# Kernel optimization log

Hardware: AMD Instinct MI355X
Metric: run time of the kernel (lower is better)

Reference implementation:

```python
"""Hybrid diffusion / flow-matching backbone: DEPTH post-norm (DeepNorm) layers of parallel head groups.

Each layer: adaLN-modulated non-affine LayerNorm of the stream -> ONE combined input projection whose
columns are partitioned among three token mixers (windowed GQA attention with per-head sink logits and
2-D axial rotary; FNet-style 2-D Fourier mixing per channel group; chunked gMLP spatial gating) ->
concatenation over head groups -> ONE output projection -> gated DeepNorm post-LN residual; then an
adaLN-modulated SwiGLU FFN with the same post-LN residual. Context tokens form an un-noised prefix that
shares all layer weights, is modulated by c_ctx, and reads only context tokens; latent tokens read their
latent window plus all context keys in one softmax.

Inputs:  x (BATCH, SEQ, D_MODEL), c (BATCH, D_MODEL), ctx (BATCH, CTX_LEN, D_MODEL), c_ctx (D_MODEL,),
         plus per-layer parameters stacked on a leading DEPTH axis.
Output:  latent stream (BATCH, SEQ, D_MODEL).
"""
import jax, jax.numpy as jnp
from jax import lax

D_MODEL = 1024
BATCH = 1
SEQ = 16384
DEPTH = 2

GRID_W = 64
CTX_LEN = 256
HEAD_DIM = 64
ATTN_HEADS = 8
KV_HEADS = 2
GQA_GROUP = ATTN_HEADS // KV_HEADS
WINDOW = 128
BLOCK = 128
N_BAND = 2 * WINDOW // BLOCK + 1
ROPE_BASE = 10000.0
AXIS_DIM = HEAD_DIM // 2
F_GROUPS = 4
F_DIM = 64
C_HEADS = 4
C_DIM = 64
CHUNK = 128
D_FF = -(-8 * D_MODEL // (3 * 256)) * 256

ATTN_W = ATTN_HEADS * HEAD_DIM
KV_W = KV_HEADS * HEAD_DIM
F_W = F_GROUPS * F_DIM
C_W = C_HEADS * C_DIM
D_MIX = ATTN_W + F_W + C_W
D_IN = ATTN_W + 2 * KV_W + F_W + 2 * C_W
SPLITS = (ATTN_W, ATTN_W + KV_W, ATTN_W + 2 * KV_W, ATTN_W + 2 * KV_W + F_W,
          ATTN_W + 2 * KV_W + F_W + C_W)
ALPHA = (2 * DEPTH) ** 0.25
BETA = (8 * DEPTH) ** -0.25
LN_EPS = 1e-6


def _ln(x):
    xf = x.astype(jnp.float32)
    mu = jnp.mean(xf, axis=-1, keepdims=True)
    var = jnp.mean(jnp.square(xf - mu), axis=-1, keepdims=True)
    return ((xf - mu) * lax.rsqrt(var + LN_EPS)).astype(x.dtype)


def _ln_affine(x, g, b):
    return _ln(x) * g + b


def _ada(cvec, w, b):
    m = (jax.nn.silu(cvec) @ w + b)[:, None, :]
    return jnp.split(m, 6, axis=-1)


def _modulate(x, shift, scale):
    return _ln(x) * (1.0 + scale) + shift


def _post_norm(x, y, gate, g, b):
    return _ln_affine(ALPHA * x + gate * y, g, b)


def _axial_rope_tables(n):
    rows = n // GRID_W
    row = jnp.repeat(jnp.arange(rows), GRID_W).astype(jnp.float32)
    col = jnp.tile(jnp.arange(GRID_W), rows).astype(jnp.float32)
    freqs = ROPE_BASE ** (-jnp.arange(0, AXIS_DIM, 2, dtype=jnp.float32) / AXIS_DIM)
    ang_r = row[:, None] * freqs
    ang_c = col[:, None] * freqs
    return (jnp.cos(ang_r), jnp.sin(ang_r), jnp.cos(ang_c), jnp.sin(ang_c))


def _rotate(x, cos, sin):
    x1, x2 = jnp.split(x, 2, axis=-1)
    cos = cos[None, :, None, :].astype(x.dtype)
    sin = sin[None, :, None, :].astype(x.dtype)
    return jnp.concatenate([x1 * cos - x2 * sin, x1 * sin + x2 * cos], axis=-1)


def _apply_axial_rope(x, rope):
    cr, sr, cc, sc = rope
    return jnp.concatenate([_rotate(x[..., :AXIS_DIM], cr, sr),
                            _rotate(x[..., AXIS_DIM:], cc, sc)], axis=-1)


def _band(t):
    B, N = t.shape[0], t.shape[1]
    nb = N // BLOCK
    tp = jnp.pad(t, ((0, 0), (WINDOW, WINDOW), (0, 0), (0, 0)))
    views = [tp[:, i * BLOCK: i * BLOCK + N].reshape(B, nb, BLOCK, KV_HEADS, HEAD_DIM)
             for i in range(N_BAND)]
    return jnp.concatenate(views, axis=2)


def _window_attention(q, k, v, kc, vc, sink):
    B, N = q.shape[0], q.shape[1]
    nb = N // BLOCK
    nw = N_BAND * BLOCK
    qb = q.reshape(B, nb, BLOCK, KV_HEADS, GQA_GROUP, HEAD_DIM) * (HEAD_DIM ** -0.5)
    kb, vb = _band(k), _band(v)
    s_win = jnp.einsum('bnqkgd,bnjkd->bkgnqj', qb, kb).astype(jnp.float32)
    q_idx = jnp.arange(BLOCK)[:, None]
    j_idx = jnp.arange(nw)[None, :]
    key_pos = jnp.arange(nb)[:, None, None] * BLOCK + j_idx[None] - WINDOW
    mask = (jnp.abs(j_idx - WINDOW - q_idx) <= WINDOW)[None] & (key_pos >= 0) & (key_pos < N)
    s_win = jnp.where(mask, s_win, -jnp.inf)
    s_ctx = jnp.einsum('bnqkgd,blkd->bkgnql', qb, kc).astype(jnp.float32)
    s_sink = jnp.broadcast_to(sink.astype(jnp.float32).reshape(1, KV_HEADS, GQA_GROUP, 1, 1, 1),
                              s_win.shape[:-1] + (1,))
    p = jax.nn.softmax(jnp.concatenate([s_win, s_ctx, s_sink], axis=-1), axis=-1).astype(v.dtype)
    L = kc.shape[1]
    o = (jnp.einsum('bkgnqj,bnjkd->bnqkgd', p[..., :nw], vb)
         + jnp.einsum('bkgnql,blkd->bnqkgd', p[..., nw:nw + L], vc))
    return o.reshape(B, N, ATTN_W)


def _context_attention(qc, kc, vc, sink):
    B, L = qc.shape[0], qc.shape[1]
    qg = qc.reshape(B, L, KV_HEADS, GQA_GROUP, HEAD_DIM) * (HEAD_DIM ** -0.5)
    s = jnp.einsum('blkgd,bmkd->bkglm', qg, kc).astype(jnp.float32)
    s_sink = jnp.broadcast_to(sink.astype(jnp.float32).reshape(1, KV_HEADS, GQA_GROUP, 1, 1),
                              s.shape[:-1] + (1,))
    p = jax.nn.softmax(jnp.concatenate([s, s_sink], axis=-1), axis=-1).astype(vc.dtype)
    o = jnp.einsum('bkglm,bmkd->blkgd', p[..., :L], vc)
    return o.reshape(B, L, ATTN_W)


def _fourier_mix(f, w_f, b_f):
    B, N = f.shape[0], f.shape[1]
    g = f.reshape(B, N, F_GROUPS, F_DIM).astype(jnp.float32)
    z = jnp.fft.fft2(g, axes=(1, 3), norm='ortho').real.astype(f.dtype)
    y = jnp.einsum('bngc,gcd->bngd', z, w_f) + b_f
    return y.reshape(B, N, F_W)


def _spatial_gating(u, v, ln_g, ln_b, w_s, b_s):
    B, N = u.shape[0], u.shape[1]
    nc = N // CHUNK
    u = jax.nn.gelu(u).reshape(B, nc, CHUNK, C_HEADS, C_DIM)
    v = _ln_affine(jax.nn.gelu(v).reshape(B, nc, CHUNK, C_HEADS, C_DIM), ln_g, ln_b)
    vs = jnp.einsum('hpq,bcqhd->bcphd', w_s, v) + b_s.T[:, :, None]
    return (u * vs).reshape(B, N, C_W)


def _split_heads(q, k, v):
    B, N = q.shape[0], q.shape[1]
    return (q.reshape(B, N, ATTN_HEADS, HEAD_DIM), k.reshape(B, N, KV_HEADS, HEAD_DIM),
            v.reshape(B, N, KV_HEADS, HEAD_DIM))


def _swiglu(h, w1, w2):
    a, b = jnp.split(h @ w1, 2, axis=-1)
    return (jax.nn.silu(a) * b) @ w2


def _layer(x, xc, c, c_ctx, rope, w_ada, b_ada, w_in, w_out, attn_sink, w_fourier, b_fourier,
           sgu_ln_g, sgu_ln_b, w_spatial, b_spatial, ln1_g, ln1_b, w_ffn_in, w_ffn_out,
           ln2_g, ln2_b, last):
    sh_m, sc_m, g_m, sh_f, sc_f, g_f = _ada(c, w_ada, b_ada)
    csh_m, csc_m, cg_m, csh_f, csc_f, cg_f = _ada(c_ctx[None], w_ada, b_ada)
    B, L = xc.shape[0], xc.shape[1]

    hc = _modulate(xc, csh_m, csc_m)
    if last:
        kc, vc = jnp.split(hc @ w_in[:, SPLITS[0]:SPLITS[2]], 2, axis=-1)
        kc = kc.reshape(B, L, KV_HEADS, HEAD_DIM)
        vc = vc.reshape(B, L, KV_HEADS, HEAD_DIM)
        xc_new = xc
    else:
        qc, kc, vc, fc, uc, gc = jnp.split(hc @ w_in, SPLITS, axis=-1)
        qc, kc, vc = _split_heads(qc, kc, vc)
        oc = jnp.concatenate([_context_attention(qc, kc, vc, attn_sink),
                              _fourier_mix(fc, w_fourier, b_fourier),
                              _spatial_gating(uc, gc, sgu_ln_g, sgu_ln_b, w_spatial, b_spatial)],
                             axis=-1)
        xc_new = _post_norm(xc, oc @ w_out, cg_m, ln1_g, ln1_b)
        xc_new = _post_norm(xc_new, _swiglu(_modulate(xc_new, csh_f, csc_f), w_ffn_in, w_ffn_out),
                            cg_f, ln2_g, ln2_b)

    h = _modulate(x, sh_m, sc_m)
    q, k, v, f, u, g = jnp.split(h @ w_in, SPLITS, axis=-1)
    q, k, v = _split_heads(q, k, v)
    q = _apply_axial_rope(q, rope)
    k = _apply_axial_rope(k, rope)
    o = jnp.concatenate([_window_attention(q, k, v, kc, vc, attn_sink),
                         _fourier_mix(f, w_fourier, b_fourier),
                         _spatial_gating(u, g, sgu_ln_g, sgu_ln_b, w_spatial, b_spatial)], axis=-1)
    x = _post_norm(x, o @ w_out, g_m, ln1_g, ln1_b)
    x = _post_norm(x, _swiglu(_modulate(x, sh_f, sc_f), w_ffn_in, w_ffn_out), g_f, ln2_g, ln2_b)
    return x, xc_new


def setup_inputs(seed: int = 0) -> dict:
    key = jax.random.key(seed)
    ks = jax.random.split(key, 24)

    def nrm(k, shape, scale):
        return jax.random.normal(k, shape, jnp.float32) * scale

    return {
        'x': nrm(ks[0], (BATCH, SEQ, D_MODEL), 1.0),
        'c': nrm(ks[1], (BATCH, D_MODEL), 1.0),
        'ctx': nrm(ks[2], (BATCH, CTX_LEN, D_MODEL), 1.0),
        'c_ctx': nrm(ks[3], (D_MODEL,), 1.0),
        'w_ada': nrm(ks[4], (DEPTH, D_MODEL, 6 * D_MODEL), 0.5 * D_MODEL ** -0.5),
        'b_ada': nrm(ks[5], (DEPTH, 6 * D_MODEL), 0.01),
        'w_in': nrm(ks[6], (DEPTH, D_MODEL, D_IN), D_MODEL ** -0.5),
        'w_out': nrm(ks[7], (DEPTH, D_MIX, D_MODEL), BETA * D_MIX ** -0.5),
        'attn_sink': nrm(ks[8], (DEPTH, ATTN_HEADS), 1.0),
        'w_fourier': nrm(ks[9], (DEPTH, F_GROUPS, F_DIM, F_DIM), F_DIM ** -0.5),
        'b_fourier': nrm(ks[10], (DEPTH, F_GROUPS, F_DIM), 0.01),
        'sgu_ln_g': 1.0 + nrm(ks[11], (DEPTH, C_HEADS, C_DIM), 0.01),
        'sgu_ln_b': nrm(ks[12], (DEPTH, C_HEADS, C_DIM), 0.01),
        'w_spatial': nrm(ks[13], (DEPTH, C_HEADS, CHUNK, CHUNK), CHUNK ** -0.5),
        'b_spatial': 1.0 + nrm(ks[14], (DEPTH, C_HEADS, CHUNK), 0.01),
        'ln1_g': 1.0 + nrm(ks[15], (DEPTH, D_MODEL), 0.01),
        'ln1_b': nrm(ks[16], (DEPTH, D_MODEL), 0.01),
        'w_ffn_in': nrm(ks[17], (DEPTH, D_MODEL, 2 * D_FF), D_MODEL ** -0.5),
        'w_ffn_out': nrm(ks[18], (DEPTH, D_FF, D_MODEL), BETA * D_FF ** -0.5),
        'ln2_g': 1.0 + nrm(ks[19], (DEPTH, D_MODEL), 0.01),
        'ln2_b': nrm(ks[20], (DEPTH, D_MODEL), 0.01),
    }


def reference(x, c, ctx, c_ctx, w_ada, b_ada, w_in, w_out, attn_sink, w_fourier, b_fourier,
              sgu_ln_g, sgu_ln_b, w_spatial, b_spatial, ln1_g, ln1_b, w_ffn_in, w_ffn_out,
              ln2_g, ln2_b):
    rope = _axial_rope_tables(x.shape[1])
    xc = ctx
    for l in range(DEPTH):
        x, xc = _layer(x, xc, c, c_ctx, rope, w_ada[l], b_ada[l], w_in[l], w_out[l], attn_sink[l],
                       w_fourier[l], b_fourier[l], sgu_ln_g[l], sgu_ln_b[l], w_spatial[l],
                       b_spatial[l], ln1_g[l], ln1_b[l], w_ffn_in[l], w_ffn_out[l], ln2_g[l],
                       ln2_b[l], l == DEPTH - 1)
    return x
```

## Files before the change

kernel.hip:

```cpp
#include <hip/hip_runtime.h>
#include <hip/hip_cooperative_groups.h>
#include <cstdio>
#include <cstdint>
#define LAS __attribute__((address_space(3)))
namespace pg8 {
#define PG8_LAS __attribute__((address_space(3)))
typedef unsigned short bf16_t;
typedef short bf16x8 __attribute__((ext_vector_type(8)));
typedef float f32x4 __attribute__((ext_vector_type(4)));
typedef unsigned u32x4 __attribute__((ext_vector_type(4)));
constexpr int BM = 256, BK = 64, HALF = 128, HTB = HALF * BK * 2  , STAGE_BYTES = 8 * HTB, NXCD = 8, WGM = 8;

__host__ __device__ __forceinline__ int lds_byte(int r, int c) { const int st = (r >> 4) * 2 + (c >> 5), rr = r & 15, cc = c & 31, ob = rr * 64 + cc * 2; return st * 1024 + (ob ^ (((ob >> 9) & 1) << 5)); }
__host__ __device__ __forceinline__ void stage_rc(int b, int& R, int& C) { const int st = b / 1024, sb = b % 1024, swz = sb ^ (((sb >> 9) & 1) << 5); R = (st >> 1) * 16 + swz / 64; C = (st & 1) * 32 + (swz % 64) / 2; }
__host__ __device__ __forceinline__ int perm32(int rho) { const int n = rho >> 4, i = rho & 15; return 8 * (i >> 2) + 4 * n + (i & 3); }

struct Unit { int pm, pn; };
struct Gemm { const bf16_t* A; const bf16_t* Bt; int M, N, K; };

struct StaticOrder {
    int nM, nN, nwg, G, c;
    __host__ __device__ void init(int M, int N, int G_, int c_) { nM = M / BM; nN = N / BM; nwg = nM * nN; G = G_; c = c_; }
    __host__ __device__ bool next(int i, Unit& u) const {
        const long L = (long)i * G + c; if (L >= nwg) return false;
        int wgid = (int)L; { const int q = nwg / NXCD, r = nwg % NXCD, xcd = wgid % NXCD, off = wgid / NXCD; wgid = (xcd < r ? xcd * (q + 1) : r * (q + 1) + (xcd - r) * q) + off; }
        const int nig = WGM * nN, gid = wgid / nig, fm = gid * WGM, gsz = (nM - fm) < WGM ? (nM - fm) : WGM;
        u.pm = fm + ((wgid % nig) % gsz); u.pn = (wgid % nig) / gsz; return true;
    }
    __device__ __forceinline__ void a_ready(const Unit&) const {}
    __device__ __forceinline__ void done(const Unit&) const {}
};

__device__ __forceinline__ unsigned cvt_pk_bf16(float lo, float hi) { unsigned r; asm volatile("v_cvt_pk_bf16_f32 %0, %1, %2" : "=v"(r) : "v"(lo), "v"(hi)); return r; }
typedef float f32x2 __attribute__((ext_vector_type(2)));
template <class Epi, class Sched, bool ALIGN_EPI = false, bool SP2 = false>
__device__ __forceinline__ void gemm_phase(PG8_LAS unsigned char* lds, const Gemm g, const Sched& S, const Epi& E) {
    const int tid = threadIdx.x, wid = __builtin_amdgcn_readfirstlane(tid >> 6), lane = tid & 63, wr = wid >> 2, wc = wid & 3, fr = lane & 15, fq = lane >> 4;
    const int K = g.K, nt = K / BK;
    unsigned voffA[2], voffB[2];
#pragma unroll
    for (int i = 0; i < 2; ++i) { int R, C; stage_rc(tid * 16 + i * 8192, R, C); const int Rb = Epi::PERM ? ((R & ~31) + perm32(R & 31)) : R;
        voffA[i] = (unsigned)(R * K + C) * 2u; voffB[i] = (unsigned)(Rb * K + C) * 2u; }
    const size_t kstep = (size_t)(BK * 2);
    const size_t hstep = (size_t)HALF * K * 2;
    const size_t tstep = 2 * hstep;
    const unsigned ldsw = (unsigned)wid * 1024u;
    const int aoff = lds_byte(wr * 64 + fr, fq * 8), boff = lds_byte(wc * 32 + fr, fq * 8);
#define PG8_SA(b, h) (((b) * 2 + (h)) * HTB)
#define PG8_SB(b, h) ((4 + (b) * 2 + (h)) * HTB)
#define PG8_STAGE(bufoff, gbase, voff) do { _Pragma("unroll") for (int _i = 0; _i < 2; ++_i) \
        __builtin_amdgcn_global_load_lds((const unsigned*)((const char*)(gbase) + (voff)[_i]), (PG8_LAS unsigned*)(lds + (bufoff) + ldsw + _i * 8192), 16, 0, 0); } while (0)
#define PG8_LDA(dst, b, h) do { _Pragma("unroll") for (int m = 0; m < 4; ++m) _Pragma("unroll") for (int k = 0; k < 2; ++k) dst[m][k] = *(const PG8_LAS bf16x8*)(lds + PG8_SA(b, h) + aoff + m * 2048 + k * 1024); } while (0)
#define PG8_LDB(dst, b, h) do { _Pragma("unroll") for (int n = 0; n < 2; ++n) _Pragma("unroll") for (int k = 0; k < 2; ++k) dst[n][k] = *(const PG8_LAS bf16x8*)(lds + PG8_SB(b, h) + boff + n * 2048 + k * 1024); } while (0)
#define PG8_MMA(ai, bj, At, Bt) do { __builtin_amdgcn_s_setprio(1); _Pragma("unroll") for (int m = 0; m < 4; ++m) _Pragma("unroll") for (int n = 0; n < 2; ++n) _Pragma("unroll") for (int k = 0; k < 2; ++k) \
        acc[ai][bj][m][n] = __builtin_amdgcn_mfma_f32_16x16x32_bf16(Bt[n][k], At[m][k], acc[ai][bj][m][n], 0, 0, 0); __builtin_amdgcn_s_setprio(0); } while (0)
#define PG8_WAIT_V(n) asm volatile("s_waitcnt vmcnt(" #n ")" ::: "memory")
#define PG8_WAIT_L(n) asm volatile("s_waitcnt lgkmcnt(" #n ")" ::: "memory")
#define PG8_BAR __builtin_amdgcn_s_barrier()
#define PG8_SCHED __builtin_amdgcn_sched_barrier(0)
    Unit cur, nxt; int ui = 0;
    if (!S.next(0, cur)) return;
    f32x4 acc[2][2][4][2];
#pragma unroll
    for (int a = 0; a < 2; ++a)
#pragma unroll
        for (int b = 0; b < 2; ++b)
#pragma unroll
            for (int m = 0; m < 4; ++m)
#pragma unroll
                for (int n = 0; n < 2; ++n) acc[a][b][m][n] = (f32x4){0.f, 0.f, 0.f, 0.f};
    bf16x8 At[4][2], B0[2][2], B1[2][2];
    const char* cA = (const char*)g.A + (size_t)cur.pm * tstep; const char* cB = (const char*)g.Bt + (size_t)cur.pn * tstep;
    S.a_ready(cur);
    if constexpr (SP2) {
        PG8_STAGE(PG8_SB(0, 0), cB, voffB); PG8_STAGE(PG8_SB(0, 1), cB + hstep, voffB); PG8_STAGE(PG8_SA(0, 0), cA, voffA); PG8_STAGE(PG8_SA(0, 1), cA + hstep, voffA);
        if (wr == 1) PG8_BAR;
        PG8_WAIT_V(2); PG8_BAR;
        PG8_STAGE(PG8_SB(1, 0), cB + kstep, voffB); PG8_STAGE(PG8_SA(1, 0), cA + kstep, voffA); PG8_STAGE(PG8_SB(1, 1), cB + hstep + kstep, voffB);
        PG8_WAIT_V(6); PG8_BAR;
    } else {
        PG8_STAGE(PG8_SB(0, 0), cB, voffB); PG8_STAGE(PG8_SA(0, 0), cA, voffA); PG8_STAGE(PG8_SB(0, 1), cB + hstep, voffB); PG8_STAGE(PG8_SA(0, 1), cA + hstep, voffA);
        if (wr == 1) PG8_BAR;
        PG8_WAIT_V(4); PG8_BAR;
        PG8_STAGE(PG8_SB(1, 0), cB + kstep, voffB); PG8_STAGE(PG8_SA(1, 0), cA + kstep, voffA); PG8_STAGE(PG8_SB(1, 1), cB + hstep + kstep, voffB);
        PG8_WAIT_V(6); PG8_BAR;
    }
    for (;;) {
        const bool has_next = S.next(ui + 1, nxt);
        const char* nA = has_next ? (const char*)g.A + (size_t)nxt.pm * tstep : cA; const char* nB = has_next ? (const char*)g.Bt + (size_t)nxt.pn * tstep : cB;
        for (int t = 0; t < nt; t += 2) {
            const bool last = (t == nt - 2);
            const char* a1 = cA + (size_t)(t + 1) * kstep;
            const char* a2 = last ? nA : cA + (size_t)(t + 2) * kstep; const char* b2 = last ? nB : cB + (size_t)(t + 2) * kstep;
            const char* a3 = a2 + kstep; const char* b3 = b2 + kstep;
            if (last && has_next) S.a_ready(nxt);
            if constexpr (SP2) {
            PG8_LDB(B0, 0, 0); PG8_LDB(B1, 0, 1); PG8_SCHED; PG8_LDA(At, 0, 0); PG8_STAGE(PG8_SA(1, 1), a1 + hstep, voffA);
            PG8_WAIT_V(8); PG8_WAIT_L(0); PG8_BAR; PG8_MMA(0, 0, At, B0); PG8_MMA(0, 1, At, B1); PG8_BAR; PG8_SCHED;
            PG8_LDA(At, 0, 1); PG8_STAGE(PG8_SB(0, 0), b2, voffB); PG8_STAGE(PG8_SB(0, 1), b2 + hstep, voffB); PG8_STAGE(PG8_SA(0, 0), a2, voffA);
            PG8_WAIT_V(8); PG8_WAIT_L(0); PG8_BAR; PG8_MMA(1, 0, At, B0); PG8_MMA(1, 1, At, B1); PG8_BAR; PG8_SCHED;
            PG8_LDB(B0, 1, 0); PG8_LDB(B1, 1, 1); PG8_SCHED; PG8_LDA(At, 1, 0); PG8_STAGE(PG8_SA(0, 1), a2 + hstep, voffA);
            PG8_WAIT_V(8); PG8_WAIT_L(0); PG8_BAR; PG8_MMA(0, 0, At, B0); PG8_MMA(0, 1, At, B1); PG8_BAR; PG8_SCHED;
            PG8_LDA(At, 1, 1); PG8_STAGE(PG8_SB(1, 0), b3, voffB); PG8_STAGE(PG8_SB(1, 1), b3 + hstep, voffB); PG8_STAGE(PG8_SA(1, 0), a3, voffA);
            PG8_WAIT_V(8); PG8_WAIT_L(0); PG8_BAR; PG8_MMA(1, 0, At, B0); PG8_MMA(1, 1, At, B1); PG8_BAR; PG8_SCHED;
            } else {
            PG8_LDB(B0, 0, 0); PG8_SCHED; PG8_LDA(At, 0, 0); PG8_STAGE(PG8_SA(1, 1), a1 + hstep, voffA);
            PG8_WAIT_L(8); PG8_BAR; PG8_WAIT_L(0); PG8_MMA(0, 0, At, B0); PG8_BAR; PG8_SCHED;
            PG8_LDB(B1, 0, 1); PG8_STAGE(PG8_SB(0, 0), b2, voffB);
            PG8_BAR; PG8_WAIT_L(0); PG8_MMA(0, 1, At, B1); PG8_BAR;
            PG8_LDA(At, 0, 1); PG8_STAGE(PG8_SA(0, 0), a2, voffA);
            PG8_BAR; PG8_WAIT_L(0); PG8_MMA(1, 0, At, B0); PG8_BAR; PG8_SCHED;
            PG8_STAGE(PG8_SB(0, 1), b2 + hstep, voffB);
            PG8_WAIT_V(6); PG8_BAR; PG8_MMA(1, 1, At, B1); PG8_BAR;
            PG8_LDB(B0, 1, 0); PG8_SCHED; PG8_LDA(At, 1, 0); PG8_STAGE(PG8_SA(0, 1), a2 + hstep, voffA);
            PG8_WAIT_L(8); PG8_BAR; PG8_WAIT_L(0); PG8_MMA(0, 0, At, B0); PG8_BAR; PG8_SCHED;
            PG8_LDB(B1, 1, 1); PG8_STAGE(PG8_SB(1, 0), b3, voffB);
            PG8_BAR; PG8_WAIT_L(0); PG8_MMA(0, 1, At, B1); PG8_BAR;
            PG8_LDA(At, 1, 1); PG8_STAGE(PG8_SA(1, 0), a3, voffA);
            PG8_BAR; PG8_WAIT_L(0); PG8_MMA(1, 0, At, B0); PG8_BAR; PG8_SCHED;
            PG8_STAGE(PG8_SB(1, 1), b3 + hstep, voffB);
            PG8_WAIT_V(6); PG8_BAR; PG8_MMA(1, 1, At, B1); PG8_BAR;
            }
        }
        if constexpr (ALIGN_EPI) { if (wr == 0) PG8_BAR; }
        if constexpr (!Epi::AFTER_DRAIN) { E(acc, cur, wr, wc, fr, fq); S.done(cur); }
        if (!has_next) break;
#pragma unroll
        for (int a = 0; a < 2; ++a)
#pragma unroll
            for (int b = 0; b < 2; ++b)
#pragma unroll
                for (int m = 0; m < 4; ++m)
#pragma unroll
                    for (int n = 0; n < 2; ++n) acc[a][b][m][n] = (f32x4){0.f, 0.f, 0.f, 0.f};
        cur = nxt; cA = nA; cB = nB; ++ui;
        if constexpr (ALIGN_EPI) { if (wr == 1) PG8_BAR; }
    }
    PG8_WAIT_V(0);
    if constexpr (!ALIGN_EPI) { if (wr == 0) PG8_BAR; }
    PG8_BAR;
    if constexpr (Epi::AFTER_DRAIN) { E.fused(acc, cur, wr, wc, fr, fq, lds, wid, lane); S.done(cur); }
#undef PG8_SA
#undef PG8_SB
#undef PG8_STAGE
#undef PG8_LDA
#undef PG8_LDB
#undef PG8_MMA
#undef PG8_WAIT_V
#undef PG8_WAIT_L
#undef PG8_BAR
#undef PG8_SCHED
}
}

namespace pg8 {
__device__ __forceinline__ float fast_sigmoid(float z) { return __builtin_amdgcn_rcpf(1.0f + __builtin_amdgcn_exp2f(-1.44269504089f * z)); }
__device__ __forceinline__ float gelu_tanh(float x) { const float z = 1.5957691216f * (x + 0.044715f * x * x * x); return x * fast_sigmoid(z); }
__device__ __forceinline__ float silu_f(float x) { return x * fast_sigmoid(x); }
typedef unsigned u32x2 __attribute__((ext_vector_type(2)));

struct EpiIn {
    static constexpr bool PERM = false, AFTER_DRAIN = false;
    bf16_t* Q; const float* rope;
    static constexpr size_t OK_ = (size_t)16640 * 512, OV_ = OK_ + (size_t)16640 * 128, OF_ = OV_ + (size_t)16640 * 128, OU_ = OF_ + (size_t)16640 * 256;
    __device__ __forceinline__ void operator()(const f32x4 (&acc)[2][2][4][2], const Unit& u, int wr, int wc, int fr, int fq) const {
        const int pn = u.pn;
        const int rbase = u.pm * BM + wr * 64 + fr;
        if (pn <= 2) {
#pragma unroll
            for (int ai = 0; ai < 2; ++ai)
#pragma unroll
                for (int m = 0; m < 4; ++m) {
                    const int row = rbase + ai * HALF + m * 16;
                    const bool latent = row < 16384;
                    const int pos = latent ? ((wc & 1) ? (row & 63) : (row >> 6)) : 0;
                    const f32x4 cs = *(const f32x4*)(rope + pos * 16 + 4 * fq);
                    const f32x4 sn = *(const f32x4*)(rope + 4096 + pos * 16 + 4 * fq);
#pragma unroll
                    for (int bj = 0; bj < 2; ++bj) {
                        const f32x4 x1 = acc[ai][bj][m][0], x2 = acc[ai][bj][m][1];
                        f32x4 o1 = x1, o2 = x2;
                        const bool isv = (pn == 2 && bj == 1);
                        if (!isv && latent) { o1 = x1 * cs - x2 * sn; o2 = x1 * sn + x2 * cs; }
                        bf16_t* dst;
                        if (pn < 2) { o1 = o1 * 0.18033688011f; o2 = o2 * 0.18033688011f; dst = Q + (size_t)row * 512 + pn * 256 + bj * HALF + wc * 32 + 4 * fq; }
                        else dst = Q + (bj == 0 ? OK_ : OV_) + (size_t)row * 128 + wc * 32 + 4 * fq;
                        u32x2 w0, w1; w0.x = cvt_pk_bf16(o1[0], o1[1]); w0.y = cvt_pk_bf16(o1[2], o1[3]); w1.x = cvt_pk_bf16(o2[0], o2[1]); w1.y = cvt_pk_bf16(o2[2], o2[3]);
                        *(u32x2*)dst = w0; *(u32x2*)(dst + 16) = w1;
                    }
                }
        } else {
            bf16_t* dstb = Q + OF_ + (size_t)(pn - 3) * ((size_t)16640 * 256);
            const bool act = pn >= 4;
#pragma unroll
            for (int ai = 0; ai < 2; ++ai)
#pragma unroll
                for (int m = 0; m < 4; ++m) {
                    const int row = rbase + ai * HALF + m * 16;
#pragma unroll
                    for (int bj = 0; bj < 2; ++bj)
#pragma unroll
                        for (int n = 0; n < 2; ++n) {
                            f32x4 v = acc[ai][bj][m][n];
                            if (act) { v[0] = gelu_tanh(v[0]); v[1] = gelu_tanh(v[1]); v[2] = gelu_tanh(v[2]); v[3] = gelu_tanh(v[3]); }
                            u32x2 w; w.x = cvt_pk_bf16(v[0], v[1]); w.y = cvt_pk_bf16(v[2], v[3]);
                            *(u32x2*)(dstb + (size_t)row * 256 + bj * HALF + wc * 32 + 16 * n + 4 * fq) = w;
                        }
                }
        }
    }
};

struct EpiSwiglu {
    static constexpr bool PERM = true, AFTER_DRAIN = false;
    bf16_t* O; int ldc;
    __device__ __forceinline__ void operator()(const f32x4 (&acc)[2][2][4][2], const Unit& u, int wr, int wc, int fr, int fq) const {
        const int row0 = u.pm * BM + wr * 64 + fr, col0 = u.pn * HALF + wc * 32 + 8 * fq;
#pragma unroll
        for (int ai = 0; ai < 2; ++ai)
#pragma unroll
            for (int m = 0; m < 4; ++m) {
                bf16_t* rowp = O + (size_t)(row0 + ai * HALF + m * 16) * ldc + col0;
                f32x4 h0, h1;
#pragma unroll
                for (int j = 0; j < 4; ++j) { h0[j] = silu_f(acc[ai][0][m][0][j]) * acc[ai][1][m][0][j]; h1[j] = silu_f(acc[ai][0][m][1][j]) * acc[ai][1][m][1][j]; }
                u32x4 w; w.x = cvt_pk_bf16(h0[0], h0[1]); w.y = cvt_pk_bf16(h0[2], h0[3]); w.z = cvt_pk_bf16(h1[0], h1[1]); w.w = cvt_pk_bf16(h1[2], h1[3]);
                *(u32x4*)rowp = w;
            }
    }
};

struct EpiRes {
    static constexpr bool PERM = false, AFTER_DRAIN = false;
    const float* res; float* out; const float* gate; const float* res_c; float* out_c; const float* gate_c; float alpha;
    __device__ __forceinline__ void operator()(const f32x4 (&acc)[2][2][4][2], const Unit& u, int wr, int wc, int fr, int fq) const {
        const bool isc = (u.pm == 64);
        const float* rp = isc ? res_c : res; float* op = isc ? out_c : out; const float* gp = isc ? gate_c : gate;
        const int row0 = (isc ? 0 : u.pm * BM) + wr * 64 + fr, col0 = u.pn * BM + wc * 32 + 4 * fq;
        f32x4 gv[2][2];
#pragma unroll
        for (int bj = 0; bj < 2; ++bj)
#pragma unroll
            for (int n = 0; n < 2; ++n) gv[bj][n] = *(const f32x4*)(gp + col0 + bj * HALF + n * 16);
#pragma unroll
        for (int ai = 0; ai < 2; ++ai)
#pragma unroll
            for (int m = 0; m < 4; ++m) {
                const size_t off = (size_t)(row0 + ai * HALF + m * 16) * 1024 + col0;
#pragma unroll
                for (int bj = 0; bj < 2; ++bj)
#pragma unroll
                    for (int n = 0; n < 2; ++n) {
                        const f32x4 r = *(const f32x4*)(rp + off + bj * HALF + n * 16);
                        *(f32x4*)(op + off + bj * HALF + n * 16) = r * alpha + gv[bj][n] * acc[ai][bj][m][n];
                    }
            }
    }
};

struct OrderX {
    StaticOrder so; int extra, xpn;
    __device__ void init(int M, int N, int G, int c, int extra_, int xpn_) { so.init(M, N, G, c); extra = extra_; xpn = xpn_; }
    __device__ bool next(int i, Unit& u) const {
        if (so.next(i, u)) return true;
        const long L = (long)i * so.G + so.c;
        if (extra && L == so.nwg) { u.pm = 64; u.pn = xpn; return true; }
        return false;
    }
    __device__ __forceinline__ void a_ready(const Unit&) const {}
    __device__ __forceinline__ void done(const Unit&) const {}
};
}

namespace cg = cooperative_groups;
typedef unsigned short bf16;
typedef short bf16x8 __attribute__((ext_vector_type(8)));
typedef short s16x4 __attribute__((ext_vector_type(4)));
typedef float f32x4 __attribute__((ext_vector_type(4)));
typedef unsigned u32x4 __attribute__((ext_vector_type(4)));
typedef unsigned u32x2 __attribute__((ext_vector_type(2)));
#define MFMA16(a, b, c) __builtin_amdgcn_mfma_f32_16x16x32_bf16((a), (b), (c), 0, 0, 0)

constexpr int NTOK = 16384, NCTX = 256, MROWS = NTOK + NCTX, DM = 1024, DFF = 2816, DIN = 1536;
constexpr float ALPHA_DN = 1.41421356237f, LN_EPS = 1e-6f, LOG2E = 1.44269504089f;
constexpr size_t MiB = 1u << 20;
constexpr size_t WS_W1 = 1 * MiB;
constexpr size_t WS_W2 = WS_W1 + 65536;
constexpr size_t WS_WC = WS_W2 + 131072;
constexpr size_t WS_ROPE = WS_WC + 262144;
constexpr size_t WS_TW = WS_ROPE + 32768;
constexpr size_t WS_WS = WS_TW + 131072;
constexpr size_t WS_WFC = WS_WS + 262144;
constexpr size_t WS_MOD = 3 * MiB;
constexpr size_t WS_WIN = 4 * MiB, WS_WOUT = 10 * MiB, WS_WF1 = 14 * MiB, WS_WF2 = 36 * MiB, WS_XC = 47 * MiB, WS_H = 48 * MiB, WS_ACT = 81 * MiB;
constexpr size_t WS_Q = WS_ACT, WS_K = WS_Q + (size_t)MROWS * 512 * 2, WS_V = WS_K + (size_t)MROWS * 128 * 2, WS_F = WS_V + (size_t)MROWS * 128 * 2,
                 WS_U = WS_F + (size_t)MROWS * 256 * 2, WS_G = WS_U + (size_t)MROWS * 256 * 2, WS_O = WS_G + (size_t)MROWS * 256 * 2,
                 WS_Y = WS_O + (size_t)MROWS * 1024 * 2, WS_YEND = WS_Y + (size_t)128 * 128 * 2 * 256 * 2;
constexpr size_t WS_HMID = WS_ACT, WS_END = 200 * MiB;
static_assert(WS_WFC + 262144 <= WS_MOD && WS_YEND <= WS_END && WS_HMID + (size_t)MROWS * DFF * 2 <= WS_END && WS_H + (size_t)MROWS * DM * 2 <= WS_ACT, "ws map");
constexpr int LDS_BYTES = 147456;

__device__ __forceinline__ unsigned f2bf(float f) { unsigned u = __builtin_bit_cast(unsigned, f); return (u + 0x7fffu + ((u >> 16) & 1u)) >> 16; }
__device__ __forceinline__ unsigned pk2(float lo, float hi) { return f2bf(lo) | (f2bf(hi) << 16); }
__device__ __forceinline__ float bf2f(unsigned short b) { return __builtin_bit_cast(float, (unsigned)b << 16); }
__device__ __forceinline__ float wave_sum(float v) {
#pragma unroll
    for (int o = 1; o < 64; o <<= 1) v += __shfl_xor(v, o);
    return v;
}

typedef short v4i16_t __attribute__((ext_vector_type(4)));
__device__ __forceinline__ s16x4 tr16(const LAS bf16* p) { return __builtin_bit_cast(s16x4, __builtin_amdgcn_ds_read_tr16_b64_v4i16((LAS v4i16_t*)p)); }
__device__ __forceinline__ bf16x8 tr16x2(const LAS bf16* p, int hi_off) { const s16x4 lo = tr16(p), hi = tr16(p + hi_off); return __builtin_shufflevector(lo, hi, 0, 1, 2, 3, 4, 5, 6, 7); }
struct Params { const float* in[21]; float* out; unsigned char* ws; };
typedef const __attribute__((address_space(4))) Params* KP;
__device__ __forceinline__ KP kparams() { KP k = (KP)__builtin_amdgcn_kernarg_segment_ptr(); asm volatile("" : "+s"(k)); return k; }
enum { I_X = 0, I_C, I_CTX, I_CCTX, I_WADA, I_BADA, I_WIN, I_WOUT, I_SINK, I_WFOUR, I_BFOUR, I_SLNG, I_SLNB, I_WSP, I_BSP, I_LN1G, I_LN1B, I_WF1, I_WF2, I_LN2G, I_LN2B };

__device__ __forceinline__ void transpose_item(const float* W, int K, int N, bf16* WT, int mode, LAS float* scr, int item, int lane) {
    const int nblk = N / 32, kb = item / nblk, nb = item % nblk, k0 = 64 * kb, n0 = 32 * nb;
    int r0 = n0;
    if (mode == 1) { r0 = (n0 < DFF) ? (256 * (n0 / 128) + (n0 % 128)) : (256 * ((n0 - DFF) / 128) + 128 + ((n0 - DFF) % 128)); }
#pragma unroll 8
    for (int i = 0; i < 32; ++i) { const int kk = 2 * i + (lane >> 5); scr[kk * 33 + (lane & 31)] = W[(size_t)(k0 + kk) * N + n0 + (lane & 31)]; }
    asm volatile("s_waitcnt lgkmcnt(0)" ::: "memory");
    const int c = lane & 7;
#pragma unroll
    for (int j = 0; j < 4; ++j) { const int n = (lane >> 3) + 8 * j; const LAS float* s = scr + (8 * c) * 33 + n;
        u32x4 o; o.x = pk2(s[0 * 33], s[1 * 33]); o.y = pk2(s[2 * 33], s[3 * 33]); o.z = pk2(s[4 * 33], s[5 * 33]); o.w = pk2(s[6 * 33], s[7 * 33]);
        *(u32x4*)(WT + (size_t)(r0 + n) * K + k0 + 8 * c) = o; }
    asm volatile("s_waitcnt lgkmcnt(0)" ::: "memory");
}

__device__ __forceinline__ void ada_item(LAS unsigned char* lds, KP p, int item) {
    LAS float* sc = (LAS float*)lds;
    LAS float* red = sc + 2048;
    const int tid = threadIdx.x, lane = tid & 63, w = tid >> 6;
    const int l = item / 96, j = item % 96;
    __syncthreads();
    for (int i = tid; i < 2048; i += 512) { const float v = (i < 1024) ? p->in[I_C][i] : p->in[I_CCTX][i - 1024]; sc[i] = v / (1.0f + __expf(-v)); }
    __syncthreads();
    const float* W = p->in[I_WADA] + (size_t)l * 1024 * 6144 + 64 * j + lane;
    float a0 = 0.f, a1 = 0.f;
#pragma unroll 8
    for (int k = 128 * w; k < 128 * w + 128; ++k) { const float wv = W[(size_t)k * 6144]; a0 += sc[k] * wv; a1 += sc[1024 + k] * wv; }
    red[(w * 2 + 0) * 64 + lane] = a0; red[(w * 2 + 1) * 64 + lane] = a1;
    __syncthreads();
    if (tid < 128) {
        const int v = tid >> 6; float s = 0.f;
#pragma unroll
        for (int ww = 0; ww < 8; ++ww) s += red[(ww * 2 + v) * 64 + lane];
        s += p->in[I_BADA][l * 6144 + 64 * j + lane];
        ((float*)(p->ws + WS_MOD))[(l * 2 + v) * 6144 + 64 * j + lane] = s;
    }
}

__device__ __forceinline__ void tables(KP p, int gtid, int gthreads) {
    bf16* W1 = (bf16*)(p->ws + WS_W1); bf16* W2 = (bf16*)(p->ws + WS_W2); bf16* WC = (bf16*)(p->ws + WS_WC);
    float* ROPE = (float*)(p->ws + WS_ROPE); float* TW = (float*)(p->ws + WS_TW); bf16* WSb = (bf16*)(p->ws + WS_WS); bf16* WFC = (bf16*)(p->ws + WS_WFC);
    for (int i = gtid; i < 256 * 128; i += gthreads) { const int row = i >> 7, n1 = i & 127, part = row >> 7, k1 = row & 127; const float s = sinpif((float)((k1 * n1) & 127) * (1.0f / 64.0f)), c = cospif((float)((k1 * n1) & 127) * (1.0f / 64.0f)); W1[i] = (bf16)f2bf(part ? -s : c); }
    for (int i = gtid; i < 256 * 256; i += gthreads) { const int row = i >> 8, kap = i & 255, pp = row >> 7, k2 = row & 127, part = kap >> 7, n2 = kap & 127; const float s = sinpif((float)((k2 * n2) & 127) * (1.0f / 64.0f)), c = cospif((float)((k2 * n2) & 127) * (1.0f / 64.0f));
        const float v = (pp == 0) ? (part == 0 ? c : s) : (part == 0 ? -s : c); W2[i] = (bf16)f2bf(v); }
    for (int i = gtid; i < 512 * 256; i += gthreads) { const int row = i >> 8, n = i & 255, part = row >> 8, k = row & 255; const float s = sinpif((float)((k * n) & 255) * (1.0f / 128.0f)), c = cospif((float)((k * n) & 255) * (1.0f / 128.0f)); WC[i] = (bf16)f2bf(part ? -s : c); }
    for (int i = gtid; i < 256 * 16; i += gthreads) { const int pos = i >> 4, fi = i & 15; const float fr = powf(10000.0f, -(float)(2 * fi) / 32.0f); const float ang = (float)pos * fr; ROPE[i] = cosf(ang); ROPE[4096 + i] = sinf(ang); }
    for (int i = gtid; i < 16384; i += gthreads) { const float s = sinpif((float)i * (1.0f / 8192.0f)), c = cospif((float)i * (1.0f / 8192.0f)); TW[2 * i] = c; TW[2 * i + 1] = s; }
    for (int i = gtid; i < 2 * 4 * 128 * 128; i += gthreads) WSb[i] = (bf16)f2bf(p->in[I_WSP][i]);
    for (int i = gtid; i < 2 * 2 * 4 * 64 * 128; i += gthreads) {
        const int K = i & 127, d = (i >> 7) & 63, g = (i >> 13) & 3, v = (i >> 15) & 1, l = i >> 16, part = K >> 6, cc = K & 63;
        const float* wf = p->in[I_WFOUR] + ((size_t)(l * 4 + g) * 64) * 64 + d; float acc = 0.f;
        for (int m = 0; m < 64; ++m) { const float s = sinpif((float)((m * cc) & 63) * (1.0f / 32.0f)), c = cospif((float)((m * cc) & 63) * (1.0f / 32.0f)); acc += (part ? s : c) * wf[m * 64]; }
        WFC[i] = (bf16)f2bf(acc * (v ? (1.0f / 128.0f) : (1.0f / 1024.0f)));
    }
}

__device__ __forceinline__ void ln_row(const float* in, float* out, const float* ga, const float* be, bf16* hrow, const float* sh, const float* sc, int lane) {
    f32x4 v[4];
#pragma unroll
    for (int j = 0; j < 4; ++j) v[j] = ((const f32x4*)in)[lane + 64 * j];
    if (ga) {
        float s = 0.f;
#pragma unroll
        for (int j = 0; j < 4; ++j) s += (v[j][0] + v[j][1]) + (v[j][2] + v[j][3]);
        const float mean = wave_sum(s) * (1.0f / DM); float q = 0.f;
#pragma unroll
        for (int j = 0; j < 4; ++j) { v[j] = v[j] - mean; q += (v[j][0] * v[j][0] + v[j][1] * v[j][1]) + (v[j][2] * v[j][2] + v[j][3] * v[j][3]); }
        const float rstd = 1.0f / sqrtf(wave_sum(q) * (1.0f / DM) + LN_EPS);
#pragma unroll
        for (int j = 0; j < 4; ++j) { const f32x4 g4 = ((const f32x4*)ga)[lane + 64 * j], b4 = ((const f32x4*)be)[lane + 64 * j]; v[j] = v[j] * rstd * g4 + b4; ((f32x4*)out)[lane + 64 * j] = v[j]; }
    }
    if (hrow) {
        float s = 0.f;
#pragma unroll
        for (int j = 0; j < 4; ++j) s += (v[j][0] + v[j][1]) + (v[j][2] + v[j][3]);
        const float mean = wave_sum(s) * (1.0f / DM); float q = 0.f;
#pragma unroll
        for (int j = 0; j < 4; ++j) { v[j] = v[j] - mean; q += (v[j][0] * v[j][0] + v[j][1] * v[j][1]) + (v[j][2] * v[j][2] + v[j][3] * v[j][3]); }
        const float rstd = 1.0f / sqrtf(wave_sum(q) * (1.0f / DM) + LN_EPS);
#pragma unroll
        for (int j = 0; j < 4; ++j) { const f32x4 s4 = ((const f32x4*)sh)[lane + 64 * j], c4 = ((const f32x4*)sc)[lane + 64 * j]; const f32x4 h = v[j] * rstd * (c4 + 1.0f) + s4;
            u32x2 w; w.x = pk2(h[0], h[1]); w.y = pk2(h[2], h[3]); ((u32x2*)hrow)[lane + 64 * j] = w; }
    }
}

__device__ __forceinline__ void attn_unit(LAS unsigned char* lds, const bf16* Q, const bf16* K, const bf16* V, bf16* O, const float* sink, int qrow0, int qpos0, int kvh, int wlo, int whi) {
    int tid = threadIdx.x; asm volatile("" : "+v"(tid));
    const int lane = tid & 63, w = tid >> 6, r16 = lane & 15, g = lane >> 4;
    LAS bf16* KS = (LAS bf16*)lds;
    LAS bf16* VS = (LAS bf16*)(lds + 64 * 72 * 2);
    const int hq = 4 * kvh + (w >> 1), qw = 64 * (w & 1);
    LAS bf16* QS = (LAS bf16*)(lds + 18432 + w * 9216);
    __syncthreads();
#pragma unroll 2
    for (int i = 0; i < 8; ++i) { const int idx = lane + 64 * i, qr = idx >> 3, ch = idx & 7;
        *(LAS u32x4*)(QS + qr * 72 + ch * 8) = *(const u32x4*)(Q + (size_t)(qrow0 + qw + qr) * 512 + hq * 64 + ch * 8); }
    f32x4 oacc[4][4];
#pragma unroll
    for (int a = 0; a < 4; ++a)
#pragma unroll
        for (int b = 0; b < 4; ++b) oacc[a][b] = (f32x4){0.f, 0.f, 0.f, 0.f};
    float mrun[4], lrun[4];
    const float sk = sink[hq] * LOG2E;
#pragma unroll
    for (int qt = 0; qt < 4; ++qt) { mrun[qt] = sk; lrun[qt] = (g == 0) ? 1.0f : 0.0f; }
    const int nwin = whi - wlo, ntiles = nwin + 4;
    const int lk = tid >> 3, lc = tid & 7;
    u32x4 kreg, vreg;
    { const int row = (0 < nwin ? wlo * 64 : NTOK) + lk; kreg = *(const u32x4*)(K + (size_t)row * 128 + kvh * 64 + lc * 8); vreg = *(const u32x4*)(V + (size_t)row * 128 + kvh * 64 + lc * 8); }
    for (int t = 0; t < ntiles; ++t) {
        __syncthreads();
        *(LAS u32x4*)(KS + lk * 72 + lc * 8) = kreg;
        *(LAS u32x4*)(VS + lk * 72 + lc * 8) = vreg;
        __syncthreads();
        if (t + 1 < ntiles) { const int tn = t + 1; const int row = (tn < nwin ? (wlo + tn) * 64 : NTOK + (tn - nwin) * 64) + lk;
            kreg = *(const u32x4*)(K + (size_t)row * 128 + kvh * 64 + lc * 8); vreg = *(const u32x4*)(V + (size_t)row * 128 + kvh * 64 + lc * 8); }
        const bool win = t < nwin; const int kpos0 = (wlo + t) * 64;
#pragma unroll
        for (int qh = 0; qh < 2; ++qh) {
            f32x4 s[4][2];
#pragma unroll
            for (int a = 0; a < 4; ++a)
#pragma unroll
                for (int b = 0; b < 2; ++b) s[a][b] = (f32x4){0.f, 0.f, 0.f, 0.f};
#pragma unroll
            for (int ks = 0; ks < 2; ++ks) {
                bf16x8 kf[4];
#pragma unroll
                for (int kt = 0; kt < 4; ++kt) kf[kt] = *(const LAS bf16x8*)(KS + (16 * kt + r16) * 72 + 32 * ks + 8 * g);
                bf16x8 qfr[2];
#pragma unroll
                for (int q2 = 0; q2 < 2; ++q2) qfr[q2] = *(const LAS bf16x8*)(QS + (16 * (2 * qh + q2) + r16) * 72 + 32 * ks + 8 * g);
#pragma unroll
                for (int kt = 0; kt < 4; ++kt)
#pragma unroll
                    for (int q2 = 0; q2 < 2; ++q2) s[kt][q2] = MFMA16(kf[kt], qfr[q2], s[kt][q2]);
            }
            if (win) {
#pragma unroll
                for (int kt = 0; kt < 4; ++kt)
#pragma unroll
                    for (int q2 = 0; q2 < 2; ++q2)
#pragma unroll
                        for (int j = 0; j < 4; ++j) { const int d = (kpos0 + 16 * kt + 4 * g + j) - (qpos0 + qw + 16 * (2 * qh + q2) + r16); if (d > 128 || d < -128) s[kt][q2][j] = -INFINITY; }
            }
#pragma unroll
            for (int q2 = 0; q2 < 2; ++q2) {
                const int qt = 2 * qh + q2;
                float mx = -INFINITY;
#pragma unroll
                for (int kt = 0; kt < 4; ++kt)
#pragma unroll
                    for (int j = 0; j < 4; ++j) mx = fmaxf(mx, s[kt][q2][j]);
                mx = fmaxf(mx, __shfl_xor(mx, 16)); mx = fmaxf(mx, __shfl_xor(mx, 32));
                const float mnew = fmaxf(mrun[qt], mx); const float alpha = __builtin_amdgcn_exp2f(mrun[qt] - mnew); mrun[qt] = mnew;
                float ps = 0.f;
#pragma unroll
                for (int kt = 0; kt < 4; ++kt)
#pragma unroll
                    for (int j = 0; j < 4; ++j) { const float pv = __builtin_amdgcn_exp2f(s[kt][q2][j] - mnew); s[kt][q2][j] = pv; ps += pv; }
                lrun[qt] = lrun[qt] * alpha + ps;
#pragma unroll
                for (int dt = 0; dt < 4; ++dt) oacc[dt][qt] = oacc[dt][qt] * alpha;
            }
#pragma unroll
            for (int kp = 0; kp < 2; ++kp) {
                bf16x8 pf[2];
#pragma unroll
                for (int q2 = 0; q2 < 2; ++q2) { u32x4 pw; pw.x = pk2(s[2 * kp][q2][0], s[2 * kp][q2][1]); pw.y = pk2(s[2 * kp][q2][2], s[2 * kp][q2][3]);
                    pw.z = pk2(s[2 * kp + 1][q2][0], s[2 * kp + 1][q2][1]); pw.w = pk2(s[2 * kp + 1][q2][2], s[2 * kp + 1][q2][3]); pf[q2] = __builtin_bit_cast(bf16x8, pw); }
#pragma unroll
                for (int dt = 0; dt < 4; ++dt) {
                    const bf16x8 vf = tr16x2(VS + (32 * kp + 4 * g + (r16 >> 2)) * 72 + 16 * dt + 4 * (r16 & 3), 16 * 72);
#pragma unroll
                    for (int q2 = 0; q2 < 2; ++q2) oacc[dt][2 * qh + q2] = MFMA16(vf, pf[q2], oacc[dt][2 * qh + q2]);
                }
            }
            __builtin_amdgcn_sched_barrier(0);
        }
    }
#pragma unroll
    for (int qt = 0; qt < 4; ++qt) {
        float l = lrun[qt]; l += __shfl_xor(l, 16); l += __shfl_xor(l, 32);
        const float inv = 1.0f / l;
        bf16* orow = O + (size_t)(qrow0 + qw + 16 * qt + r16) * 1024 + hq * 64 + 4 * g;
#pragma unroll
        for (int dt = 0; dt < 4; ++dt) { const f32x4 o = oacc[dt][qt] * inv; u32x2 wv; wv.x = pk2(o[0], o[1]); wv.y = pk2(o[2], o[3]); *(u32x2*)(orow + 16 * dt) = wv; }
    }
}

__device__ __forceinline__ void attn_unit_ref(const bf16* Q, const bf16* K, const bf16* V, bf16* O, const float* sink, int qrow0, int qpos0, int hq, int wlo, int whi) {
    int tid = threadIdx.x; asm volatile("" : "+v"(tid));
    const int qi = tid >> 2, part = tid & 3, kvh = hq >> 2;
    float q[16], o[16];
    { const bf16* qp = Q + (size_t)(qrow0 + qi) * 512 + hq * 64 + part * 16;
#pragma unroll
      for (int e = 0; e < 16; ++e) { q[e] = bf2f(qp[e]); o[e] = 0.f; } }
    float m = sink[hq] * LOG2E, l = 1.0f;
    const int nwin = (whi - wlo) * 64, nk = nwin + 256;
#pragma unroll 1
    for (int j = 0; j < nk; ++j) {
        const int row = j < nwin ? wlo * 64 + j : NTOK + (j - nwin);
        const bf16* kp = K + (size_t)row * 128 + kvh * 64 + part * 16; const bf16* vp = V + (size_t)row * 128 + kvh * 64 + part * 16;
        float s = 0.f;
#pragma unroll
        for (int e = 0; e < 16; ++e) s += q[e] * bf2f(kp[e]);
        s += __shfl_xor(s, 1); s += __shfl_xor(s, 2);
        if (j < nwin) { const int d = row - (qpos0 + qi); if (d > 128 || d < -128) s = -INFINITY; }
        const float mn = fmaxf(m, s), a = exp2f(m - mn), pj = exp2f(s - mn); m = mn; l = l * a + pj;
#pragma unroll
        for (int e = 0; e < 16; ++e) o[e] = o[e] * a + pj * bf2f(vp[e]);
    }
    const float inv = 1.0f / l;
    bf16* op = O + (size_t)(qrow0 + qi) * 1024 + hq * 64 + part * 16;
#pragma unroll
    for (int e = 0; e < 16; ++e) op[e] = (bf16)f2bf(o[e] * inv);
}

__device__ __forceinline__ void sgu_unit(LAS unsigned char* lds, const bf16* U, const bf16* G, bf16* O, const bf16* WSb, const float* bs, const float* lng, const float* lnb, int row0) {
    int tid = threadIdx.x; asm volatile("" : "+v"(tid));
    const int lane = tid & 63, w = tid >> 6, r16 = lane & 15, g = lane >> 4;
    LAS bf16* VN = (LAS bf16*)lds;
    __syncthreads();
    { const int q = tid >> 2, part = tid & 3;
#pragma unroll 1
      for (int h = 0; h < 4; ++h) {
        const u32x4 a = *(const u32x4*)(G + (size_t)(row0 + q) * 256 + h * 64 + part * 16), b = *(const u32x4*)(G + (size_t)(row0 + q) * 256 + h * 64 + part * 16 + 8);
        float x[16];
#pragma unroll
        for (int e = 0; e < 4; ++e) { x[2 * e] = bf2f((unsigned short)(a[e] & 0xffffu)); x[2 * e + 1] = bf2f((unsigned short)(a[e] >> 16)); x[8 + 2 * e] = bf2f((unsigned short)(b[e] & 0xffffu)); x[8 + 2 * e + 1] = bf2f((unsigned short)(b[e] >> 16)); }
        float s = 0.f;
#pragma unroll
        for (int e = 0; e < 16; ++e) s += x[e];
        s += __shfl_xor(s, 1); s += __shfl_xor(s, 2);
        const float mean = s * (1.0f / 64.0f); float qq = 0.f;
#pragma unroll
        for (int e = 0; e < 16; ++e) { x[e] -= mean; qq += x[e] * x[e]; }
        qq += __shfl_xor(qq, 1); qq += __shfl_xor(qq, 2);
        const float rstd = 1.0f / sqrtf(qq * (1.0f / 64.0f) + LN_EPS);
#pragma unroll
        for (int e = 0; e < 16; ++e) { const int dd = part * 16 + e; x[e] = x[e] * rstd * lng[h * 64 + dd] + lnb[h * 64 + dd]; }
        { u32x4 w0, w1; w0.x = pk2(x[0], x[1]); w0.y = pk2(x[2], x[3]); w0.z = pk2(x[4], x[5]); w0.w = pk2(x[6], x[7]); w1.x = pk2(x[8], x[9]); w1.y = pk2(x[10], x[11]); w1.z = pk2(x[12], x[13]); w1.w = pk2(x[14], x[15]);
          *(LAS u32x4*)(VN + q * 264 + h * 64 + part * 16) = w0; *(LAS u32x4*)(VN + q * 264 + h * 64 + part * 16 + 8) = w1; }
      } }
    __syncthreads();
#pragma unroll 1
    for (int h = 0; h < 4; ++h) {
        f32x4 acc[4];
#pragma unroll
        for (int nt = 0; nt < 4; ++nt) acc[nt] = (f32x4){0.f, 0.f, 0.f, 0.f};
#pragma unroll
        for (int ks = 0; ks < 4; ++ks) {
            const bf16x8 af = *(const bf16x8*)(WSb + ((size_t)h * 128 + 16 * w + r16) * 128 + 32 * ks + 8 * g);
#pragma unroll
            for (int nt = 0; nt < 4; ++nt) { const bf16x8 bfr = tr16x2(VN + (32 * ks + 8 * g + (r16 >> 2)) * 264 + h * 64 + 16 * nt + 4 * (r16 & 3), 4 * 264); acc[nt] = MFMA16(af, bfr, acc[nt]); }
        }
#pragma unroll
        for (int j = 0; j < 4; ++j) { const int pp = 16 * w + 4 * g + j; const float bias = bs[h * 128 + pp];
#pragma unroll
            for (int nt = 0; nt < 4; ++nt) { const int col = h * 64 + 16 * nt + r16; const float u = bf2f(U[(size_t)(row0 + pp) * 256 + col]); O[(size_t)(row0 + pp) * 1024 + 768 + col] = (bf16)f2bf(u * (acc[nt][j] + bias)); } }
    }
}

__device__ __forceinline__ void fft1_item(LAS unsigned char* lds, const bf16* F, bf16* Y, const bf16* W1, const float* TW, int n2, int hc) {
    int tid = threadIdx.x; asm volatile("" : "+v"(tid));
    const int lane = tid & 63, w = tid >> 6, r16 = lane & 15, g = lane >> 4;
    LAS bf16* FN = (LAS bf16*)lds;
    __syncthreads();
#pragma unroll 1
    for (int i = 0; i < 4; ++i) { const int idx = tid + 512 * i, n1 = idx >> 4, ch = idx & 15; *(LAS u32x4*)(FN + n1 * 136 + ch * 8) = *(const u32x4*)(F + (size_t)(128 * n1 + n2) * 256 + hc * 128 + ch * 8); }
    __syncthreads();
    f32x4 ar[8], ai[8];
#pragma unroll
    for (int nt = 0; nt < 8; ++nt) { ar[nt] = (f32x4){0.f, 0.f, 0.f, 0.f}; ai[nt] = (f32x4){0.f, 0.f, 0.f, 0.f}; }
#pragma unroll
    for (int ks = 0; ks < 4; ++ks) {
        const bf16x8 a_re = *(const bf16x8*)(W1 + (size_t)(16 * w + r16) * 128 + 32 * ks + 8 * g), a_im = *(const bf16x8*)(W1 + (size_t)(128 + 16 * w + r16) * 128 + 32 * ks + 8 * g);
#pragma unroll
        for (int nt = 0; nt < 8; ++nt) { const bf16x8 bfr = tr16x2(FN + (32 * ks + 8 * g + (r16 >> 2)) * 136 + 16 * nt + 4 * (r16 & 3), 4 * 136); ar[nt] = MFMA16(a_re, bfr, ar[nt]); ai[nt] = MFMA16(a_im, bfr, ai[nt]); }
    }
#pragma unroll
    for (int j = 0; j < 4; ++j) { const int k1 = 16 * w + 4 * g + j; const int m = (n2 * k1) & 16383; const float tc = TW[2 * m], ts = TW[2 * m + 1];
        bf16* yrow = Y + ((size_t)(n2 * 128 + k1) * 2) * 256 + hc * 128 + r16;
#pragma unroll
        for (int nt = 0; nt < 8; ++nt) { const float yr = ar[nt][j] * tc + ai[nt][j] * ts, yi = ai[nt][j] * tc - ar[nt][j] * ts; yrow[16 * nt] = (bf16)f2bf(yr); yrow[256 + 16 * nt] = (bf16)f2bf(yi); } }
}

__device__ __forceinline__ void fft2_item(LAS unsigned char* lds, const bf16* Bsrc, int sA, int sB, const bf16* Amat, int re_row0, int im_row0, const bf16* Wfc, const float* bfour, bf16* O, int tok0, int tok_stride, int hc) {
    int tid = threadIdx.x; asm volatile("" : "+v"(tid));
    const int lane = tid & 63, w = tid >> 6, r16 = lane & 15, g = lane >> 4;
    LAS bf16* YN = (LAS bf16*)lds;
    __syncthreads();
#pragma unroll 2
    for (int i = 0; i < 8; ++i) { const int idx = tid + 512 * i, kap = idx >> 4, ch = idx & 15; *(LAS u32x4*)(YN + kap * 136 + ch * 8) = *(const u32x4*)(Bsrc + (size_t)(kap >> 7) * sA + (size_t)(kap & 127) * sB + hc * 128 + ch * 8); }
    __syncthreads();
    f32x4 xr[8], xi[8];
#pragma unroll
    for (int nt = 0; nt < 8; ++nt) { xr[nt] = (f32x4){0.f, 0.f, 0.f, 0.f}; xi[nt] = (f32x4){0.f, 0.f, 0.f, 0.f}; }
#pragma unroll 2
    for (int ks = 0; ks < 8; ++ks) {
        const bf16x8 a_re = *(const bf16x8*)(Amat + (size_t)(re_row0 + 16 * w + r16) * 256 + 32 * ks + 8 * g), a_im = *(const bf16x8*)(Amat + (size_t)(im_row0 + 16 * w + r16) * 256 + 32 * ks + 8 * g);
#pragma unroll
        for (int nt = 0; nt < 8; ++nt) { const bf16x8 bfr = tr16x2(YN + (32 * ks + 8 * g + (r16 >> 2)) * 136 + 16 * nt + 4 * (r16 & 3), 4 * 136); xr[nt] = MFMA16(a_re, bfr, xr[nt]); xi[nt] = MFMA16(a_im, bfr, xi[nt]); }
    }
    __syncthreads();
    LAS bf16* XT = YN;
#pragma unroll
    for (int nt = 0; nt < 8; ++nt)
#pragma unroll
        for (int j = 0; j < 4; ++j) { LAS bf16* xp = XT + (16 * w + 4 * g + j) * 264 + (nt >> 2) * 128 + 16 * (nt & 3) + r16; xp[0] = (bf16)f2bf(xr[nt][j]); xp[64] = (bf16)f2bf(xi[nt][j]); }
    __syncthreads();
#pragma unroll 1
    for (int gl = 0; gl < 2; ++gl) {
        const int gg = 2 * hc + gl;
        f32x4 acc[4];
#pragma unroll
        for (int nt = 0; nt < 4; ++nt) acc[nt] = (f32x4){0.f, 0.f, 0.f, 0.f};
#pragma unroll
        for (int ks = 0; ks < 4; ++ks) {
            const bf16x8 af = *(const LAS bf16x8*)(XT + (16 * w + r16) * 264 + gl * 128 + 32 * ks + 8 * g);
#pragma unroll
            for (int nt = 0; nt < 4; ++nt) { const bf16x8 bfr = *(const bf16x8*)(Wfc + ((size_t)gg * 64 + 16 * nt + r16) * 128 + 32 * ks + 8 * g); acc[nt] = MFMA16(af, bfr, acc[nt]); }
        }
#pragma unroll
        for (int j = 0; j < 4; ++j) { const size_t tok = (size_t)tok0 + (size_t)(16 * w + 4 * g + j) * tok_stride;
#pragma unroll
            for (int nt = 0; nt < 4; ++nt) { const int d = 16 * nt + r16; O[tok * 1024 + 512 + gg * 64 + d] = (bf16)f2bf(acc[nt][j] + bfour[gg * 64 + d]); } }
    }
}

#define XB_TMO      128
#define XB_XCNT(j)  (256  + 64 * (j))
#define XB_XSUB(j)  (1280 + 64 * (j))
#define XB_XGEN(j)  (2304 + 64 * (j))
#define XB_TOP      3328
#define XB_TOPGEN   3392
#define XCD_BAR_WORDS 3456
#define XB_SPIN_CAP (1u << 18)

__device__ __forceinline__ unsigned xb_ld(unsigned* p)              { return __hip_atomic_load(p, __ATOMIC_RELAXED, __HIP_MEMORY_SCOPE_AGENT); }
__device__ __forceinline__ unsigned xb_add(unsigned* p, unsigned v) { return __hip_atomic_fetch_add(p, v, __ATOMIC_RELAXED, __HIP_MEMORY_SCOPE_AGENT); }
__device__ __forceinline__ unsigned xb_xcc_id() { return (unsigned)__builtin_amdgcn_s_getreg((3 << 11) | 20) & 0xFu; }
#define XB_SPIN(cond, bar) do { unsigned _sp = 0; while (cond) { __builtin_amdgcn_s_sleep(1); \
    if ((++_sp & 255u) == 0u) { if (xb_ld(&(bar)[XB_TMO])) break; if (_sp > XB_SPIN_CAP) { atomicAdd(&(bar)[XB_TMO], 1u); break; } } } } while (0)

struct XcdBarrier {
    unsigned* bar; unsigned x;
    volatile LAS unsigned* st;
};

__device__ __forceinline__ XcdBarrier xcd_barrier_post(unsigned* bar, volatile LAS unsigned* st) {
    XcdBarrier b; b.bar = bar; b.x = xb_xcc_id(); b.st = st;
    if (threadIdx.x == 0) (void)xb_add(&bar[XB_XCNT(b.x)], 1u);
    return b;
}
__device__ __forceinline__ void xcd_barrier_complete(unsigned* bar, unsigned x, unsigned& nloc, unsigned& nx) {
    const unsigned G = gridDim.x * gridDim.y * gridDim.z;
    unsigned sum, cnt, mine, sp = 0u;
    for (;;) {
        sum = 0u; cnt = 0u; mine = 0u;
#pragma unroll
        for (unsigned j = 0; j < 16; ++j) { const unsigned c = xb_ld(&bar[XB_XCNT(j)]); sum += c; cnt += (c > 0u) ? 1u : 0u; mine = (j == x) ? c : mine; }
        if (sum == G) break;
        __builtin_amdgcn_s_sleep(1);
        if ((++sp & 255u) == 0u) { if (xb_ld(&bar[XB_TMO])) break; if (sp > XB_SPIN_CAP) { atomicAdd(&bar[XB_TMO], 1u); break; } }
    }
    nloc = mine > 0u ? mine : 1u; nx = cnt > 0u ? cnt : 1u;
}

__device__ __forceinline__ void xcd_barrier(const XcdBarrier& b) {
    asm volatile("s_waitcnt vmcnt(0)" ::: "memory");
    __syncthreads();
    if (threadIdx.x == 0) {
        unsigned* bar = b.bar;
        __builtin_amdgcn_s_waitcnt(0);
        unsigned nloc = b.st[0], nx = b.st[1];
        if (nloc == 0u) { xcd_barrier_complete(bar, b.x, nloc, nx); b.st[0] = nloc; b.st[1] = nx; }
        const unsigned old = xb_add(&bar[XB_XSUB(b.x)], 1u);
        const unsigned gen = old / nloc;
        if (old + 1u == (gen + 1u) * nloc) {
            __builtin_amdgcn_fence(__ATOMIC_RELEASE, "agent");
            asm volatile("s_waitcnt vmcnt(0)" ::: "memory");
            const unsigned og = xb_add(&bar[XB_TOP], 1u);
            const unsigned tg = og / nx;
            if (og + 1u == (tg + 1u) * nx) xb_add(&bar[XB_TOPGEN], 1u);
            else XB_SPIN(xb_ld(&bar[XB_TOPGEN]) == tg, bar);
            __builtin_amdgcn_fence(__ATOMIC_ACQUIRE, "agent");
            xb_add(&bar[XB_XGEN(b.x)], 1u);
            asm volatile("s_waitcnt vmcnt(0)" ::: "memory");
        } else {
            XB_SPIN(xb_ld(&bar[XB_XGEN(b.x)]) == gen, bar);
            __builtin_amdgcn_fence(__ATOMIC_ACQUIRE, "agent");
            asm volatile("s_waitcnt vmcnt(0)" ::: "memory");
        }
    }
    __syncthreads();
}

#ifndef REP_PB
#define REP_PB 1
#endif
#ifndef REP_PC
#define REP_PC 1
#endif
#ifndef REP_PD
#define REP_PD 1
#endif
#ifndef REP_PG
#define REP_PG 1
#endif
#define WSP(T, off) ((T*)(ws + (off)))
__global__ void __launch_bounds__(512, 2) fwd_megakernel(Params p_unused) {
    extern __shared__ __attribute__((aligned(16))) unsigned char lds[];
    cg::grid_group grid = cg::this_grid();
    LAS unsigned char* L = (LAS unsigned char*)lds;
    volatile LAS unsigned* xb_st = (volatile LAS unsigned*)(L + LDS_BYTES - 64);
    if (threadIdx.x < 2) xb_st[threadIdx.x] = 0u;
    __syncthreads();
    { XcdBarrier b0 = xcd_barrier_post((unsigned*)(kparams()->ws), xb_st); (void)b0; }
#define GSYNC() do { XcdBarrier b_; b_.bar = (unsigned*)(kparams()->ws); b_.x = xb_xcc_id(); b_.st = xb_st; xcd_barrier(b_); } while (0)

    {
        KP k = kparams();
        const int G = gridDim.x, bid = blockIdx.x;
        for (int it = bid; it < 192; it += G) ada_item(L, k, it);
        __syncthreads();
    }
    {
        KP k = kparams(); unsigned char* ws = k->ws;
        const int tid = threadIdx.x, lane = tid & 63, w = tid >> 6, G = gridDim.x, gw = blockIdx.x * 8 + w, NGW = G * 8;
        LAS float* scr = (LAS float*)(L + w * 16384);
        constexpr int I_IN = 16 * 48, I_OUT = 16 * 32, I_F1 = 16 * 176, I_F2 = 44 * 32, PER_L = I_IN + I_OUT + I_F1 + I_F2;
        for (int it = gw; it < 2 * PER_L; it += NGW) {
            const int l = it / PER_L; int r = it % PER_L;
            if (r < I_IN) { transpose_item(k->in[I_WIN] + (size_t)l * 1024 * 1536, 1024, 1536, WSP(bf16, WS_WIN) + (size_t)l * 1536 * 1024, 0, scr, r, lane); continue; } r -= I_IN;
            if (r < I_OUT) { transpose_item(k->in[I_WOUT] + (size_t)l * 1024 * 1024, 1024, 1024, WSP(bf16, WS_WOUT) + (size_t)l * 1024 * 1024, 0, scr, r, lane); continue; } r -= I_OUT;
            if (r < I_F1) { transpose_item(k->in[I_WF1] + (size_t)l * 1024 * 5632, 1024, 5632, WSP(bf16, WS_WF1) + (size_t)l * 5632 * 1024, 1, scr, r, lane); continue; } r -= I_F1;
            transpose_item(k->in[I_WF2] + (size_t)l * 2816 * 1024, 2816, 1024, WSP(bf16, WS_WF2) + (size_t)l * 1024 * 2816, 0, scr, r, lane);
        }
    }
    tables(kparams(), blockIdx.x * 512 + threadIdx.x, gridDim.x * 512);
    grid.sync();

    {
        KP k = kparams(); unsigned char* ws = k->ws;
        const int tid = threadIdx.x, lane = tid & 63, w = tid >> 6, gw = blockIdx.x * 8 + w, NGW = gridDim.x * 8;
        const float* MOD = WSP(const float, WS_MOD);
        for (int r = gw; r < MROWS; r += NGW) {
            const bool isc = r >= NTOK; const float* md = MOD + (isc ? 6144 : 0);
            const float* src = isc ? k->in[I_CTX] + (size_t)(r - NTOK) * DM : k->in[I_X] + (size_t)r * DM;
            ln_row(src, nullptr, nullptr, nullptr, WSP(bf16, WS_H) + (size_t)r * DM, md, md + 1024, lane);
        }
    }
    GSYNC();

#pragma unroll
    for (int l = 0; l < 2; ++l) {
        const bool first = (l == 0);
        const int Mrows = first ? MROWS : NTOK;
        for (int rep_ = 0; rep_ < REP_PB; ++rep_) { if (rep_) GSYNC();
        {
            KP k = kparams(); unsigned char* ws = k->ws;
            pg8::Gemm g{WSP(bf16, WS_H), WSP(bf16, WS_WIN) + (size_t)l * 1536 * 1024, Mrows, DIN, DM};
            pg8::OrderX S; S.init(Mrows, DIN, gridDim.x, blockIdx.x, first ? 0 : 1, 2);
            pg8::EpiIn E{WSP(bf16, WS_Q), WSP(const float, WS_ROPE)};
            pg8::gemm_phase<pg8::EpiIn, pg8::OrderX, true, true>(L, g, S, E);
        }
        }
        GSYNC();
        for (int rep_ = 0; rep_ < REP_PC; ++rep_) { if (rep_) GSYNC();
        {
            const int n_att = first ? 260 : 256, n_f1 = 256, n_sgu = first ? 130 : 128;
            const int G = gridDim.x;
            for (int u = blockIdx.x; u < n_att + n_f1 + n_sgu; u += G) {
                KP k = kparams(); unsigned char* ws = k->ws;
                if (u < n_att) {
                    const float* sink = k->in[I_SINK] + l * 8;
                    if (u < 256) { const int nb = u >> 1, kvh = u & 1; const int wlo = (nb > 0 ? 2 * (nb - 1) : 0), whi = (2 * (nb + 2) < 256 ? 2 * (nb + 2) : 256);

#ifndef NO_ATT
#ifdef ATT_REF
                        for (int hh = 0; hh < 4; ++hh) attn_unit_ref(WSP(bf16, WS_Q), WSP(bf16, WS_K), WSP(bf16, WS_V), WSP(bf16, WS_O), sink, 128 * nb, 128 * nb, 4 * kvh + hh, wlo, whi);
#else
                        attn_unit(L, WSP(bf16, WS_Q), WSP(bf16, WS_K), WSP(bf16, WS_V), WSP(bf16, WS_O), sink, 128 * nb, 128 * nb, kvh, wlo, whi);
#endif
#endif
 }
                    else { const int cu = u - 256;
#ifndef NO_ATT
 attn_unit(L, WSP(bf16, WS_Q), WSP(bf16, WS_K), WSP(bf16, WS_V), WSP(bf16, WS_O), sink, NTOK + 128 * (cu >> 1), 0, cu & 1, 0, 0);
#endif
 }
                } else if (u < n_att + n_f1) { const int it = u - n_att;
#ifndef NO_F1
 fft1_item(L, WSP(bf16, WS_F), WSP(bf16, WS_Y), WSP(const bf16, WS_W1), WSP(const float, WS_TW), it >> 1, it & 1);
#endif
 }
                else { const int ch = u - n_att - n_f1;

#ifndef NO_SGU
                    sgu_unit(L, WSP(bf16, WS_U), WSP(bf16, WS_G), WSP(bf16, WS_O), WSP(const bf16, WS_WS) + (size_t)l * 4 * 128 * 128, k->in[I_BSP] + l * 512, k->in[I_SLNG] + l * 256, k->in[I_SLNB] + l * 256, 128 * ch);
#endif
 }
            }
        }
        }
        GSYNC();
        for (int rep_ = 0; rep_ < REP_PD; ++rep_) { if (rep_) GSYNC();
        {
            const int n_f2 = first ? 260 : 256;
            const int G = gridDim.x;
            for (int u = blockIdx.x; u < n_f2; u += G) {
                KP k = kparams(); unsigned char* ws = k->ws;
                const bf16* wfc_l = WSP(const bf16, WS_WFC) + (size_t)(l * 2 + 0) * 4 * 64 * 128; const bf16* wfc_c = WSP(const bf16, WS_WFC) + (size_t)(l * 2 + 1) * 4 * 64 * 128;
                const float* bfo = k->in[I_BFOUR] + l * 256;
                if (u < 256) { const int k1 = u >> 1, hc = u & 1;
#ifndef NO_F2
 fft2_item(L, WSP(bf16, WS_Y) + (size_t)k1 * 512, 256, 65536, WSP(const bf16, WS_W2), 0, 128, wfc_l, bfo, WSP(bf16, WS_O), k1, 128, hc);
#endif
 }
                else { const int cu = u - 256, mh = cu >> 1, hc = cu & 1;
#ifndef NO_F2
 fft2_item(L, WSP(bf16, WS_F) + (size_t)NTOK * 256, 32768, 256, WSP(const bf16, WS_WC), 128 * mh, 256 + 128 * mh, wfc_c, bfo, WSP(bf16, WS_O), NTOK + 128 * mh, 1, hc);
#endif
 }
            }
        }
        }
        GSYNC();
        {
            KP k = kparams(); unsigned char* ws = k->ws;
            const float* modl = WSP(const float, WS_MOD) + (size_t)l * 2 * 6144;
            pg8::Gemm g{WSP(bf16, WS_O), WSP(bf16, WS_WOUT) + (size_t)l * 1024 * 1024, Mrows, DM, DM};
            pg8::OrderX S; S.init(Mrows, DM, gridDim.x, blockIdx.x, 0, 0);
            pg8::EpiRes E{first ? k->in[I_X] : (const float*)k->out, k->out, modl + 2048, k->in[I_CTX], WSP(float, WS_XC), modl + 6144 + 2048, ALPHA_DN};
            pg8::gemm_phase<pg8::EpiRes, pg8::OrderX, true, true>(L, g, S, E);
        }
        GSYNC();
        {
            KP k = kparams(); unsigned char* ws = k->ws;
            const int tid = threadIdx.x, lane = tid & 63, w = tid >> 6, gw = blockIdx.x * 8 + w, NGW = gridDim.x * 8;
            const float* modl = WSP(const float, WS_MOD) + (size_t)l * 2 * 6144;
            for (int r = gw; r < Mrows; r += NGW) {
                const bool isc = r >= NTOK; const float* md = modl + (isc ? 6144 : 0);
                float* row = isc ? WSP(float, WS_XC) + (size_t)(r - NTOK) * DM : k->out + (size_t)r * DM;
                ln_row(row, row, k->in[I_LN1G] + l * DM, k->in[I_LN1B] + l * DM, WSP(bf16, WS_H) + (size_t)r * DM, md + 3072, md + 4096, lane);
            }
        }
        GSYNC();
        for (int rep_ = 0; rep_ < REP_PG; ++rep_) { if (rep_) GSYNC();
        {
            KP k = kparams(); unsigned char* ws = k->ws;
            pg8::Gemm g{WSP(bf16, WS_H), WSP(bf16, WS_WF1) + (size_t)l * 5632 * 1024, Mrows, 2 * DFF, DM};
            pg8::OrderX S; S.init(Mrows, 2 * DFF, gridDim.x, blockIdx.x, 0, 0);
            pg8::EpiSwiglu E{WSP(bf16, WS_HMID), DFF};
            pg8::gemm_phase<pg8::EpiSwiglu, pg8::OrderX, true, true>(L, g, S, E);
        }
        }
        GSYNC();
        {
            KP k = kparams(); unsigned char* ws = k->ws;
            const float* modl = WSP(const float, WS_MOD) + (size_t)l * 2 * 6144;
            pg8::Gemm g{WSP(bf16, WS_HMID), WSP(bf16, WS_WF2) + (size_t)l * 1024 * 2816, Mrows, DM, DFF};
            pg8::OrderX S; S.init(Mrows, DM, gridDim.x, blockIdx.x, 0, 0);
            pg8::EpiRes E{k->out, k->out, modl + 5120, WSP(float, WS_XC), WSP(float, WS_XC), modl + 6144 + 5120, ALPHA_DN};
            pg8::gemm_phase<pg8::EpiRes, pg8::OrderX, true, true>(L, g, S, E);
        }
        GSYNC();
        {
            KP k = kparams(); unsigned char* ws = k->ws;
            const int tid = threadIdx.x, lane = tid & 63, w = tid >> 6, gw = blockIdx.x * 8 + w, NGW = gridDim.x * 8;
            for (int r = gw; r < Mrows; r += NGW) {
                const bool isc = r >= NTOK; const float* mdn = WSP(const float, WS_MOD) + (size_t)2 * 6144 + (isc ? 6144 : 0);
                float* row = isc ? WSP(float, WS_XC) + (size_t)(r - NTOK) * DM : k->out + (size_t)r * DM;
                ln_row(row, row, k->in[I_LN2G] + l * DM, k->in[I_LN2B] + l * DM, first ? WSP(bf16, WS_H) + (size_t)r * DM : nullptr, mdn, mdn + 1024, lane);
            }
        }
        if (first) GSYNC();
    }
}

extern "C" void kernel_launch(void* const* d_in, const int* in_sizes, int n_in, void* d_out, int out_size, void* d_ws, size_t ws_size, hipStream_t stream) {
    static int grid_blocks = 0;
    if (!grid_blocks) {
        int dev = 0, cus = 0, per_cu = 0;
        hipGetDevice(&dev);
        hipDeviceGetAttribute(&cus, hipDeviceAttributeMultiprocessorCount, dev);
        hipFuncSetAttribute((const void*)fwd_megakernel, hipFuncAttributeMaxDynamicSharedMemorySize, LDS_BYTES);
        hipOccupancyMaxActiveBlocksPerMultiprocessor(&per_cu, (const void*)fwd_megakernel, 512, LDS_BYTES);
        if (per_cu < 1) per_cu = 1;
        grid_blocks = cus * per_cu;
        if (n_in != 21 || ws_size < WS_END) fprintf(stderr, "kernel_launch: unexpected n_in %d or ws_size %zu\n", n_in, ws_size);
    }
    if (hipMemsetAsync(d_ws, 0, 16384, stream) != hipSuccess) fprintf(stderr, "kernel_launch: memset of barrier words failed\n");
    Params p{};
    for (int i = 0; i < 21; ++i) p.in[i] = (const float*)d_in[i];
    p.out = (float*)d_out; p.ws = (unsigned char*)d_ws;
    void* args[] = {&p};
    hipError_t e = hipLaunchCooperativeKernel((const void*)fwd_megakernel, dim3(grid_blocks), dim3(512), args, LDS_BYTES, stream);
    if (e != hipSuccess) fprintf(stderr, "cooperative launch failed: %s (grid %d)\n", hipGetErrorString(e), grid_blocks);
}
```

Baseline: 1.430 ms.

## Move residual gating into LayerNorm pass and overlap context-row GEMMs with latent work

```diff
diff --git a/kernel.hip b/kernel.hip
--- a/kernel.hip
+++ b/kernel.hip
@@ -35,7 +35,8 @@
 typedef float f32x2 __attribute__((ext_vector_type(2)));
 template <class Epi, class Sched, bool ALIGN_EPI = false, bool SP2 = false>
 __device__ __forceinline__ void gemm_phase(PG8_LAS unsigned char* lds, const Gemm g, const Sched& S, const Epi& E) {
-    const int tid = threadIdx.x, wid = __builtin_amdgcn_readfirstlane(tid >> 6), lane = tid & 63, wr = wid >> 2, wc = wid & 3, fr = lane & 15, fq = lane >> 4;
+    int tid_ = threadIdx.x; asm volatile("" : "+v"(tid_));
+    const int tid = tid_, wid = __builtin_amdgcn_readfirstlane(tid >> 6), lane = tid & 63, wr = wid >> 2, wc = wid & 3, fr = lane & 15, fq = lane >> 4;
     const int K = g.K, nt = K / BK;
     unsigned voffA[2], voffB[2];
 #pragma unroll
@@ -153,125 +154,6 @@
 }
 }
 
-namespace pg8 {
-__device__ __forceinline__ float fast_sigmoid(float z) { return __builtin_amdgcn_rcpf(1.0f + __builtin_amdgcn_exp2f(-1.44269504089f * z)); }
-__device__ __forceinline__ float gelu_tanh(float x) { const float z = 1.5957691216f * (x + 0.044715f * x * x * x); return x * fast_sigmoid(z); }
-__device__ __forceinline__ float silu_f(float x) { return x * fast_sigmoid(x); }
-typedef unsigned u32x2 __attribute__((ext_vector_type(2)));
-
-struct EpiIn {
-    static constexpr bool PERM = false, AFTER_DRAIN = false;
-    bf16_t* Q; const float* rope;
-    static constexpr size_t OK_ = (size_t)16640 * 512, OV_ = OK_ + (size_t)16640 * 128, OF_ = OV_ + (size_t)16640 * 128, OU_ = OF_ + (size_t)16640 * 256;
-    __device__ __forceinline__ void operator()(const f32x4 (&acc)[2][2][4][2], const Unit& u, int wr, int wc, int fr, int fq) const {
-        const int pn = u.pn;
-        const int rbase = u.pm * BM + wr * 64 + fr;
-        if (pn <= 2) {
-#pragma unroll
-            for (int ai = 0; ai < 2; ++ai)
-#pragma unroll
-                for (int m = 0; m < 4; ++m) {
-                    const int row = rbase + ai * HALF + m * 16;
-                    const bool latent = row < 16384;
-                    const int pos = latent ? ((wc & 1) ? (row & 63) : (row >> 6)) : 0;
-                    const f32x4 cs = *(const f32x4*)(rope + pos * 16 + 4 * fq);
-                    const f32x4 sn = *(const f32x4*)(rope + 4096 + pos * 16 + 4 * fq);
-#pragma unroll
-                    for (int bj = 0; bj < 2; ++bj) {
-                        const f32x4 x1 = acc[ai][bj][m][0], x2 = acc[ai][bj][m][1];
-                        f32x4 o1 = x1, o2 = x2;
-                        const bool isv = (pn == 2 && bj == 1);
-                        if (!isv && latent) { o1 = x1 * cs - x2 * sn; o2 = x1 * sn + x2 * cs; }
-                        bf16_t* dst;
-                        if (pn < 2) { o1 = o1 * 0.18033688011f; o2 = o2 * 0.18033688011f; dst = Q + (size_t)row * 512 + pn * 256 + bj * HALF + wc * 32 + 4 * fq; }
-                        else dst = Q + (bj == 0 ? OK_ : OV_) + (size_t)row * 128 + wc * 32 + 4 * fq;
-                        u32x2 w0, w1; w0.x = cvt_pk_bf16(o1[0], o1[1]); w0.y = cvt_pk_bf16(o1[2], o1[3]); w1.x = cvt_pk_bf16(o2[0], o2[1]); w1.y = cvt_pk_bf16(o2[2], o2[3]);
-                        *(u32x2*)dst = w0; *(u32x2*)(dst + 16) = w1;
-                    }
-                }
-        } else {
-            bf16_t* dstb = Q + OF_ + (size_t)(pn - 3) * ((size_t)16640 * 256);
-            const bool act = pn >= 4;
-#pragma unroll
-            for (int ai = 0; ai < 2; ++ai)
-#pragma unroll
-                for (int m = 0; m < 4; ++m) {
-                    const int row = rbase + ai * HALF + m * 16;
-#pragma unroll
-                    for (int bj = 0; bj < 2; ++bj)
-#pragma unroll
-                        for (int n = 0; n < 2; ++n) {
-                            f32x4 v = acc[ai][bj][m][n];
-                            if (act) { v[0] = gelu_tanh(v[0]); v[1] = gelu_tanh(v[1]); v[2] = gelu_tanh(v[2]); v[3] = gelu_tanh(v[3]); }
-                            u32x2 w; w.x = cvt_pk_bf16(v[0], v[1]); w.y = cvt_pk_bf16(v[2], v[3]);
-                            *(u32x2*)(dstb + (size_t)row * 256 + bj * HALF + wc * 32 + 16 * n + 4 * fq) = w;
-                        }
-                }
-        }
-    }
-};
-
-struct EpiSwiglu {
-    static constexpr bool PERM = true, AFTER_DRAIN = false;
-    bf16_t* O; int ldc;
-    __device__ __forceinline__ void operator()(const f32x4 (&acc)[2][2][4][2], const Unit& u, int wr, int wc, int fr, int fq) const {
-        const int row0 = u.pm * BM + wr * 64 + fr, col0 = u.pn * HALF + wc * 32 + 8 * fq;
-#pragma unroll
-        for (int ai = 0; ai < 2; ++ai)
-#pragma unroll
-            for (int m = 0; m < 4; ++m) {
-                bf16_t* rowp = O + (size_t)(row0 + ai * HALF + m * 16) * ldc + col0;
-                f32x4 h0, h1;
-#pragma unroll
-                for (int j = 0; j < 4; ++j) { h0[j] = silu_f(acc[ai][0][m][0][j]) * acc[ai][1][m][0][j]; h1[j] = silu_f(acc[ai][0][m][1][j]) * acc[ai][1][m][1][j]; }
-                u32x4 w; w.x = cvt_pk_bf16(h0[0], h0[1]); w.y = cvt_pk_bf16(h0[2], h0[3]); w.z = cvt_pk_bf16(h1[0], h1[1]); w.w = cvt_pk_bf16(h1[2], h1[3]);
-                *(u32x4*)rowp = w;
-            }
-    }
-};
-
-struct EpiRes {
-    static constexpr bool PERM = false, AFTER_DRAIN = false;
-    const float* res; float* out; const float* gate; const float* res_c; float* out_c; const float* gate_c; float alpha;
-    __device__ __forceinline__ void operator()(const f32x4 (&acc)[2][2][4][2], const Unit& u, int wr, int wc, int fr, int fq) const {
-        const bool isc = (u.pm == 64);
-        const float* rp = isc ? res_c : res; float* op = isc ? out_c : out; const float* gp = isc ? gate_c : gate;
-        const int row0 = (isc ? 0 : u.pm * BM) + wr * 64 + fr, col0 = u.pn * BM + wc * 32 + 4 * fq;
-        f32x4 gv[2][2];
-#pragma unroll
-        for (int bj = 0; bj < 2; ++bj)
-#pragma unroll
-            for (int n = 0; n < 2; ++n) gv[bj][n] = *(const f32x4*)(gp + col0 + bj * HALF + n * 16);
-#pragma unroll
-        for (int ai = 0; ai < 2; ++ai)
-#pragma unroll
-            for (int m = 0; m < 4; ++m) {
-                const size_t off = (size_t)(row0 + ai * HALF + m * 16) * 1024 + col0;
-#pragma unroll
-                for (int bj = 0; bj < 2; ++bj)
-#pragma unroll
-                    for (int n = 0; n < 2; ++n) {
-                        const f32x4 r = *(const f32x4*)(rp + off + bj * HALF + n * 16);
-                        *(f32x4*)(op + off + bj * HALF + n * 16) = r * alpha + gv[bj][n] * acc[ai][bj][m][n];
-                    }
-            }
-    }
-};
-
-struct OrderX {
-    StaticOrder so; int extra, xpn;
-    __device__ void init(int M, int N, int G, int c, int extra_, int xpn_) { so.init(M, N, G, c); extra = extra_; xpn = xpn_; }
-    __device__ bool next(int i, Unit& u) const {
-        if (so.next(i, u)) return true;
-        const long L = (long)i * so.G + so.c;
-        if (extra && L == so.nwg) { u.pm = 64; u.pn = xpn; return true; }
-        return false;
-    }
-    __device__ __forceinline__ void a_ready(const Unit&) const {}
-    __device__ __forceinline__ void done(const Unit&) const {}
-};
-}
-
 namespace cg = cooperative_groups;
 typedef unsigned short bf16;
 typedef short bf16x8 __attribute__((ext_vector_type(8)));
@@ -312,10 +194,168 @@
 typedef short v4i16_t __attribute__((ext_vector_type(4)));
 __device__ __forceinline__ s16x4 tr16(const LAS bf16* p) { return __builtin_bit_cast(s16x4, __builtin_amdgcn_ds_read_tr16_b64_v4i16((LAS v4i16_t*)p)); }
 __device__ __forceinline__ bf16x8 tr16x2(const LAS bf16* p, int hi_off) { const s16x4 lo = tr16(p), hi = tr16(p + hi_off); return __builtin_shufflevector(lo, hi, 0, 1, 2, 3, 4, 5, 6, 7); }
+__device__ __forceinline__ int ltid() { int t = threadIdx.x; asm volatile("" : "+v"(t)); return t; }
+__device__ __forceinline__ int lbid() { int b = blockIdx.x; asm volatile("" : "+s"(b)); return b; }
+__device__ __forceinline__ int lgdim() { int g = gridDim.x; asm volatile("" : "+s"(g)); return g; }
 struct Params { const float* in[21]; float* out; unsigned char* ws; };
 typedef const __attribute__((address_space(4))) Params* KP;
 __device__ __forceinline__ KP kparams() { KP k = (KP)__builtin_amdgcn_kernarg_segment_ptr(); asm volatile("" : "+s"(k)); return k; }
 enum { I_X = 0, I_C, I_CTX, I_CCTX, I_WADA, I_BADA, I_WIN, I_WOUT, I_SINK, I_WFOUR, I_BFOUR, I_SLNG, I_SLNB, I_WSP, I_BSP, I_LN1G, I_LN1B, I_WF1, I_WF2, I_LN2G, I_LN2B };
+
+namespace pg8 {
+__device__ __forceinline__ float fast_sigmoid(float z) { return __builtin_amdgcn_rcpf(1.0f + __builtin_amdgcn_exp2f(-1.44269504089f * z)); }
+__device__ __forceinline__ float gelu_tanh(float x) { const float z = 1.5957691216f * (x + 0.044715f * x * x * x); return x * fast_sigmoid(z); }
+__device__ __forceinline__ float silu_f(float x) { return x * fast_sigmoid(x); }
+typedef unsigned u32x2 __attribute__((ext_vector_type(2)));
+
+struct EpiIn {
+    static constexpr bool PERM = false, AFTER_DRAIN = false;
+    int dummy;
+    static constexpr size_t OK_ = (size_t)16640 * 512, OV_ = OK_ + (size_t)16640 * 128, OF_ = OV_ + (size_t)16640 * 128, OU_ = OF_ + (size_t)16640 * 256;
+    __device__ __forceinline__ void operator()(const f32x4 (&acc)[2][2][4][2], const Unit& u, int wr, int wc, int fr, int fq) const {
+        const int pn = u.pn;
+        const int rbase = u.pm * BM + wr * 64 + fr;
+        unsigned char* ws_ = kparams()->ws; bf16_t* Q = (bf16_t*)(ws_ + WS_Q); const float* rope = (const float*)(ws_ + WS_ROPE);
+        if (pn <= 2) {
+#pragma unroll
+            for (int ai = 0; ai < 2; ++ai)
+#pragma unroll
+                for (int m = 0; m < 4; ++m) {
+                    const int row = rbase + ai * HALF + m * 16;
+                    const bool latent = row < 16384;
+                    const int pos = latent ? ((wc & 1) ? (row & 63) : (row >> 6)) : 0;
+                    const f32x4 cs = *(const f32x4*)(rope + pos * 16 + 4 * fq);
+                    const f32x4 sn = *(const f32x4*)(rope + 4096 + pos * 16 + 4 * fq);
+#pragma unroll
+                    for (int bj = 0; bj < 2; ++bj) {
+                        const f32x4 x1 = acc[ai][bj][m][0], x2 = acc[ai][bj][m][1];
+                        f32x4 o1 = x1, o2 = x2;
+                        const bool isv = (pn == 2 && bj == 1);
+                        if (!isv && latent) { o1 = x1 * cs - x2 * sn; o2 = x1 * sn + x2 * cs; }
+                        bf16_t* dst;
+                        if (pn < 2) { o1 = o1 * 0.18033688011f; o2 = o2 * 0.18033688011f; dst = Q + (size_t)row * 512 + pn * 256 + bj * HALF + wc * 32 + 4 * fq; }
+                        else dst = Q + (bj == 0 ? OK_ : OV_) + (size_t)row * 128 + wc * 32 + 4 * fq;
+                        u32x2 w0, w1; w0.x = cvt_pk_bf16(o1[0], o1[1]); w0.y = cvt_pk_bf16(o1[2], o1[3]); w1.x = cvt_pk_bf16(o2[0], o2[1]); w1.y = cvt_pk_bf16(o2[2], o2[3]);
+                        *(u32x2*)dst = w0; *(u32x2*)(dst + 16) = w1;
+                    }
+                }
+        } else {
+            bf16_t* dstb = Q + OF_ + (size_t)(pn - 3) * ((size_t)16640 * 256);
+            const bool act = pn >= 4;
+#pragma unroll
+            for (int ai = 0; ai < 2; ++ai)
+#pragma unroll
+                for (int m = 0; m < 4; ++m) {
+                    const int row = rbase + ai * HALF + m * 16;
+#pragma unroll
+                    for (int bj = 0; bj < 2; ++bj)
+#pragma unroll
+                        for (int n = 0; n < 2; ++n) {
+                            f32x4 v = acc[ai][bj][m][n];
+                            if (act) { v[0] = gelu_tanh(v[0]); v[1] = gelu_tanh(v[1]); v[2] = gelu_tanh(v[2]); v[3] = gelu_tanh(v[3]); }
+                            u32x2 w; w.x = cvt_pk_bf16(v[0], v[1]); w.y = cvt_pk_bf16(v[2], v[3]);
+                            *(u32x2*)(dstb + (size_t)row * 256 + bj * HALF + wc * 32 + 16 * n + 4 * fq) = w;
+                        }
+                }
+        }
+    }
+};
+
+struct EpiSwiglu {
+    static constexpr bool PERM = true, AFTER_DRAIN = false;
+    int dummy;
+    __device__ __forceinline__ void operator()(const f32x4 (&acc)[2][2][4][2], const Unit& u, int wr, int wc, int fr, int fq) const {
+        const int row0 = u.pm * BM + wr * 64 + fr, col0 = u.pn * HALF + wc * 32 + 8 * fq;
+        bf16_t* O = (bf16_t*)(kparams()->ws + WS_HMID); constexpr int ldc = DFF;
+#pragma unroll
+        for (int ai = 0; ai < 2; ++ai)
+#pragma unroll
+            for (int m = 0; m < 4; ++m) {
+                bf16_t* rowp = O + (size_t)(row0 + ai * HALF + m * 16) * ldc + col0;
+                f32x4 h0, h1;
+#pragma unroll
+                for (int j = 0; j < 4; ++j) { h0[j] = silu_f(acc[ai][0][m][0][j]) * acc[ai][1][m][0][j]; h1[j] = silu_f(acc[ai][0][m][1][j]) * acc[ai][1][m][1][j]; }
+                u32x4 w; w.x = cvt_pk_bf16(h0[0], h0[1]); w.y = cvt_pk_bf16(h0[2], h0[3]); w.z = cvt_pk_bf16(h1[0], h1[1]); w.w = cvt_pk_bf16(h1[2], h1[3]);
+                *(u32x4*)rowp = w;
+            }
+    }
+};
+
+struct EpiY {
+    static constexpr bool PERM = true, AFTER_DRAIN = false;
+    int dummy;
+    __device__ __forceinline__ void operator()(const f32x4 (&acc)[2][2][4][2], const Unit& u, int wr, int wc, int fr, int fq) const {
+        bf16_t* O = (bf16_t*)(kparams()->ws + WS_H);
+        const int row0 = u.pm * BM + wr * 64 + fr, col0 = u.pn * BM + wc * 32 + 8 * fq;
+#pragma unroll
+        for (int ai = 0; ai < 2; ++ai)
+#pragma unroll
+            for (int m = 0; m < 4; ++m) {
+                bf16_t* rowp = O + (size_t)(row0 + ai * HALF + m * 16) * 1024 + col0;
+#pragma unroll
+                for (int bj = 0; bj < 2; ++bj) { const f32x4 v0 = acc[ai][bj][m][0], v1 = acc[ai][bj][m][1];
+                    u32x4 w; w.x = cvt_pk_bf16(v0[0], v0[1]); w.y = cvt_pk_bf16(v0[2], v0[3]); w.z = cvt_pk_bf16(v1[0], v1[1]); w.w = cvt_pk_bf16(v1[2], v1[3]);
+                    *(u32x4*)(rowp + bj * HALF) = w; }
+            }
+    }
+};
+
+struct EpiRes {
+    static constexpr bool PERM = false, AFTER_DRAIN = false;
+    int l, ffn;
+    __device__ __forceinline__ void operator()(const f32x4 (&acc)[2][2][4][2], const Unit& u, int wr, int wc, int fr, int fq) const {
+        const bool isc = (u.pm == 64);
+        KP k = kparams(); unsigned char* ws_ = k->ws; float* xc = (float*)(ws_ + WS_XC); const float alpha = ALPHA_DN;
+        const float* gp = (const float*)(ws_ + WS_MOD) + (size_t)(l * 2 + (isc ? 1 : 0)) * 6144 + (ffn ? 5120 : 2048);
+        const float* rp = isc ? (ffn ? (const float*)xc : k->in[I_CTX]) : ((ffn || l) ? (const float*)k->out : k->in[I_X]); float* op = isc ? xc : k->out;
+        const int row0 = (isc ? 0 : u.pm * BM) + wr * 64 + fr, col0 = u.pn * BM + wc * 32 + 4 * fq;
+        f32x4 gv[2][2];
+#pragma unroll
+        for (int bj = 0; bj < 2; ++bj)
+#pragma unroll
+            for (int n = 0; n < 2; ++n) gv[bj][n] = *(const f32x4*)(gp + col0 + bj * HALF + n * 16);
+#pragma unroll
+        for (int ai = 0; ai < 2; ++ai)
+#pragma unroll
+            for (int m = 0; m < 4; ++m) {
+                const size_t off = (size_t)(row0 + ai * HALF + m * 16) * 1024 + col0;
+#pragma unroll
+                for (int bj = 0; bj < 2; ++bj)
+#pragma unroll
+                    for (int n = 0; n < 2; ++n) {
+                        const f32x4 r = *(const f32x4*)(rp + off + bj * HALF + n * 16);
+                        *(f32x4*)(op + off + bj * HALF + n * 16) = r * alpha + gv[bj][n] * acc[ai][bj][m][n];
+                    }
+            }
+    }
+};
+
+struct OrderX {
+    StaticOrder so; int extra, xpn;
+    __device__ void init(int M, int N, int G, int c, int extra_, int xpn_) { so.init(M, N, G, c); extra = extra_; xpn = xpn_; }
+    __device__ bool next(int i, Unit& u) const {
+        if (so.next(i, u)) return true;
+        const long L = (long)i * so.G + so.c;
+        if (extra && L == so.nwg) { u.pm = 64; u.pn = xpn; return true; }
+        return false;
+    }
+    __device__ __forceinline__ void a_ready(const Unit&) const {}
+    __device__ __forceinline__ void done(const Unit&) const {}
+};
+struct OrderC {
+    int c0, n, c;
+    __device__ bool next(int i, Unit& u) const { if (i == 0 && c >= c0 && c - c0 < n) { u.pm = 64; u.pn = c - c0; return true; } return false; }
+    __device__ __forceinline__ void a_ready(const Unit&) const {}
+    __device__ __forceinline__ void done(const Unit&) const {}
+};
+struct OrderS {
+    StaticOrder so; int active;
+    __device__ void init(int M, int N, int Geff, int c) { so.init(M, N, Geff, c); active = c < Geff; }
+    __device__ bool next(int i, Unit& u) const { return active && so.next(i, u); }
+    __device__ __forceinline__ void a_ready(const Unit&) const {}
+    __device__ __forceinline__ void done(const Unit&) const {}
+};
+}
 
 __device__ __forceinline__ void transpose_item(const float* W, int K, int N, bf16* WT, int mode, LAS float* scr, int item, int lane) {
     const int nblk = N / 32, kb = item / nblk, nb = item % nblk, k0 = 64 * kb, n0 = 32 * nb;
@@ -373,10 +413,16 @@
     }
 }
 
-__device__ __forceinline__ void ln_row(const float* in, float* out, const float* ga, const float* be, bf16* hrow, const float* sh, const float* sc, int lane) {
+__device__ __forceinline__ void ln_row(const float* in, float* out, const float* ga, const float* be, bf16* hrow, const float* sh, const float* sc, int lane, const bf16* yrow = nullptr, const float* gate = nullptr) {
     f32x4 v[4];
 #pragma unroll
     for (int j = 0; j < 4; ++j) v[j] = ((const f32x4*)in)[lane + 64 * j];
+    if (yrow) {
+#pragma unroll
+        for (int j = 0; j < 4; ++j) { const u32x2 yw = ((const u32x2*)yrow)[lane + 64 * j]; const f32x4 g4 = ((const f32x4*)gate)[lane + 64 * j];
+            f32x4 y4; y4[0] = bf2f((unsigned short)(yw.x & 0xffffu)); y4[1] = bf2f((unsigned short)(yw.x >> 16)); y4[2] = bf2f((unsigned short)(yw.y & 0xffffu)); y4[3] = bf2f((unsigned short)(yw.y >> 16));
+            v[j] = v[j] * ALPHA_DN + g4 * y4; }
+    }
     if (ga) {
         float s = 0.f;
 #pragma unroll
@@ -434,6 +480,10 @@
         if (t + 1 < ntiles) { const int tn = t + 1; const int row = (tn < nwin ? (wlo + tn) * 64 : NTOK + (tn - nwin) * 64) + lk;
             kreg = *(const u32x4*)(K + (size_t)row * 128 + kvh * 64 + lc * 8); vreg = *(const u32x4*)(V + (size_t)row * 128 + kvh * 64 + lc * 8); }
         const bool win = t < nwin; const int kpos0 = (wlo + t) * 64;
+        const int drel = kpos0 - (qpos0 + qw);
+        const bool dead = win && (drel >= 192 || drel <= -192);
+        const bool partial = win && (drel == 128 || drel == -128);
+        if (!dead) {
 #pragma unroll
         for (int qh = 0; qh < 2; ++qh) {
             f32x4 s[4][2];
@@ -454,7 +504,7 @@
 #pragma unroll
                     for (int q2 = 0; q2 < 2; ++q2) s[kt][q2] = MFMA16(kf[kt], qfr[q2], s[kt][q2]);
             }
-            if (win) {
+            if (partial) {
 #pragma unroll
                 for (int kt = 0; kt < 4; ++kt)
 #pragma unroll
@@ -485,8 +535,8 @@
             for (int kp = 0; kp < 2; ++kp) {
                 bf16x8 pf[2];
 #pragma unroll
-                for (int q2 = 0; q2 < 2; ++q2) { u32x4 pw; pw.x = pk2(s[2 * kp][q2][0], s[2 * kp][q2][1]); pw.y = pk2(s[2 * kp][q2][2], s[2 * kp][q2][3]);
-                    pw.z = pk2(s[2 * kp + 1][q2][0], s[2 * kp + 1][q2][1]); pw.w = pk2(s[2 * kp + 1][q2][2], s[2 * kp + 1][q2][3]); pf[q2] = __builtin_bit_cast(bf16x8, pw); }
+                for (int q2 = 0; q2 < 2; ++q2) { u32x4 pw; pw.x = pg8::cvt_pk_bf16(s[2 * kp][q2][0], s[2 * kp][q2][1]); pw.y = pg8::cvt_pk_bf16(s[2 * kp][q2][2], s[2 * kp][q2][3]);
+                    pw.z = pg8::cvt_pk_bf16(s[2 * kp + 1][q2][0], s[2 * kp + 1][q2][1]); pw.w = pg8::cvt_pk_bf16(s[2 * kp + 1][q2][2], s[2 * kp + 1][q2][3]); pf[q2] = __builtin_bit_cast(bf16x8, pw); }
 #pragma unroll
                 for (int dt = 0; dt < 4; ++dt) {
                     const bf16x8 vf = tr16x2(VS + (32 * kp + 4 * g + (r16 >> 2)) * 72 + 16 * dt + 4 * (r16 & 3), 16 * 72);
@@ -495,6 +545,7 @@
                 }
             }
             __builtin_amdgcn_sched_barrier(0);
+        }
         }
     }
 #pragma unroll
@@ -535,14 +586,14 @@
     for (int e = 0; e < 16; ++e) op[e] = (bf16)f2bf(o[e] * inv);
 }
 
-__device__ __forceinline__ void sgu_unit(LAS unsigned char* lds, const bf16* U, const bf16* G, bf16* O, const bf16* WSb, const float* bs, const float* lng, const float* lnb, int row0) {
+__device__ __forceinline__ void sgu_unit(LAS unsigned char* lds, const bf16* U, const bf16* G, bf16* O, const bf16* WSb, const float* bs, const float* lng, const float* lnb, int row0, int h0) {
     int tid = threadIdx.x; asm volatile("" : "+v"(tid));
     const int lane = tid & 63, w = tid >> 6, r16 = lane & 15, g = lane >> 4;
     LAS bf16* VN = (LAS bf16*)lds;
     __syncthreads();
     { const int q = tid >> 2, part = tid & 3;
-#pragma unroll 1
-      for (int h = 0; h < 4; ++h) {
+#pragma unroll
+      for (int h = h0; h < h0 + 2; ++h) {
         const u32x4 a = *(const u32x4*)(G + (size_t)(row0 + q) * 256 + h * 64 + part * 16), b = *(const u32x4*)(G + (size_t)(row0 + q) * 256 + h * 64 + part * 16 + 8);
         float x[16];
 #pragma unroll
@@ -563,7 +614,7 @@
       } }
     __syncthreads();
 #pragma unroll 1
-    for (int h = 0; h < 4; ++h) {
+    for (int h = h0; h < h0 + 2; ++h) {
         f32x4 acc[4];
 #pragma unroll
         for (int nt = 0; nt < 4; ++nt) acc[nt] = (f32x4){0.f, 0.f, 0.f, 0.f};
@@ -585,8 +636,11 @@
     const int lane = tid & 63, w = tid >> 6, r16 = lane & 15, g = lane >> 4;
     LAS bf16* FN = (LAS bf16*)lds;
     __syncthreads();
-#pragma unroll 1
-    for (int i = 0; i < 4; ++i) { const int idx = tid + 512 * i, n1 = idx >> 4, ch = idx & 15; *(LAS u32x4*)(FN + n1 * 136 + ch * 8) = *(const u32x4*)(F + (size_t)(128 * n1 + n2) * 256 + hc * 128 + ch * 8); }
+    { u32x4 sv[4];
+#pragma unroll
+      for (int i = 0; i < 4; ++i) { const int idx = tid + 512 * i, n1 = idx >> 4, ch = idx & 15; sv[i] = *(const u32x4*)(F + (size_t)(128 * n1 + n2) * 256 + hc * 128 + ch * 8); }
+#pragma unroll
+      for (int i = 0; i < 4; ++i) { const int idx = tid + 512 * i, n1 = idx >> 4, ch = idx & 15; *(LAS u32x4*)(FN + n1 * 136 + ch * 8) = sv[i]; } }
     __syncthreads();
     f32x4 ar[8], ai[8];
 #pragma unroll
@@ -609,13 +663,16 @@
     const int lane = tid & 63, w = tid >> 6, r16 = lane & 15, g = lane >> 4;
     LAS bf16* YN = (LAS bf16*)lds;
     __syncthreads();
-#pragma unroll 2
-    for (int i = 0; i < 8; ++i) { const int idx = tid + 512 * i, kap = idx >> 4, ch = idx & 15; *(LAS u32x4*)(YN + kap * 136 + ch * 8) = *(const u32x4*)(Bsrc + (size_t)(kap >> 7) * sA + (size_t)(kap & 127) * sB + hc * 128 + ch * 8); }
+    { u32x4 sv[8];
+#pragma unroll
+      for (int i = 0; i < 8; ++i) { const int idx = tid + 512 * i, kap = idx >> 4, ch = idx & 15; sv[i] = *(const u32x4*)(Bsrc + (size_t)(kap >> 7) * sA + (size_t)(kap & 127) * sB + hc * 128 + ch * 8); }
+#pragma unroll
+      for (int i = 0; i < 8; ++i) { const int idx = tid + 512 * i, kap = idx >> 4, ch = idx & 15; *(LAS u32x4*)(YN + kap * 136 + ch * 8) = sv[i]; } }
     __syncthreads();
     f32x4 xr[8], xi[8];
 #pragma unroll
     for (int nt = 0; nt < 8; ++nt) { xr[nt] = (f32x4){0.f, 0.f, 0.f, 0.f}; xi[nt] = (f32x4){0.f, 0.f, 0.f, 0.f}; }
-#pragma unroll 2
+#pragma unroll 4
     for (int ks = 0; ks < 8; ++ks) {
         const bf16x8 a_re = *(const bf16x8*)(Amat + (size_t)(re_row0 + 16 * w + r16) * 256 + 32 * ks + 8 * g), a_im = *(const bf16x8*)(Amat + (size_t)(im_row0 + 16 * w + r16) * 256 + 32 * ks + 8 * g);
 #pragma unroll
@@ -740,13 +797,13 @@
 
     {
         KP k = kparams();
-        const int G = gridDim.x, bid = blockIdx.x;
+        const int G = lgdim(), bid = lbid();
         for (int it = bid; it < 192; it += G) ada_item(L, k, it);
         __syncthreads();
     }
     {
         KP k = kparams(); unsigned char* ws = k->ws;
-        const int tid = threadIdx.x, lane = tid & 63, w = tid >> 6, G = gridDim.x, gw = blockIdx.x * 8 + w, NGW = G * 8;
+        const int tid = ltid(), lane = tid & 63, w = tid >> 6, G = lgdim(), gw = lbid() * 8 + w, NGW = G * 8;
         LAS float* scr = (LAS float*)(L + w * 16384);
         constexpr int I_IN = 16 * 48, I_OUT = 16 * 32, I_F1 = 16 * 176, I_F2 = 44 * 32, PER_L = I_IN + I_OUT + I_F1 + I_F2;
         for (int it = gw; it < 2 * PER_L; it += NGW) {
@@ -757,12 +814,12 @@
             transpose_item(k->in[I_WF2] + (size_t)l * 2816 * 1024, 2816, 1024, WSP(bf16, WS_WF2) + (size_t)l * 1024 * 2816, 0, scr, r, lane);
         }
     }
-    tables(kparams(), blockIdx.x * 512 + threadIdx.x, gridDim.x * 512);
+    tables(kparams(), lbid() * 512 + ltid(), lgdim() * 512);
     grid.sync();
 
     {
         KP k = kparams(); unsigned char* ws = k->ws;
-        const int tid = threadIdx.x, lane = tid & 63, w = tid >> 6, gw = blockIdx.x * 8 + w, NGW = gridDim.x * 8;
+        const int tid = ltid(), lane = tid & 63, w = tid >> 6, gw = lbid() * 8 + w, NGW = lgdim() * 8;
         const float* MOD = WSP(const float, WS_MOD);
         for (int r = gw; r < MROWS; r += NGW) {
             const bool isc = r >= NTOK; const float* md = MOD + (isc ? 6144 : 0);
@@ -772,126 +829,123 @@
     }
     GSYNC();
 
-#pragma unroll
+#pragma unroll 1
     for (int l = 0; l < 2; ++l) {
         const bool first = (l == 0);
-        const int Mrows = first ? MROWS : NTOK;
-        for (int rep_ = 0; rep_ < REP_PB; ++rep_) { if (rep_) GSYNC();
         {
             KP k = kparams(); unsigned char* ws = k->ws;
+            const int Mrows = first ? MROWS : NTOK;
             pg8::Gemm g{WSP(bf16, WS_H), WSP(bf16, WS_WIN) + (size_t)l * 1536 * 1024, Mrows, DIN, DM};
-            pg8::OrderX S; S.init(Mrows, DIN, gridDim.x, blockIdx.x, first ? 0 : 1, 2);
-            pg8::EpiIn E{WSP(bf16, WS_Q), WSP(const float, WS_ROPE)};
+            pg8::OrderX S; S.init(Mrows, DIN, lgdim(), lbid(), first ? 0 : 1, 2);
+            pg8::EpiIn E{0};
             pg8::gemm_phase<pg8::EpiIn, pg8::OrderX, true, true>(L, g, S, E);
         }
-        }
         GSYNC();
-        for (int rep_ = 0; rep_ < REP_PC; ++rep_) { if (rep_) GSYNC();
         {
-            const int n_att = first ? 260 : 256, n_f1 = 256, n_sgu = first ? 130 : 128;
-            const int G = gridDim.x;
-            for (int u = blockIdx.x; u < n_att + n_f1 + n_sgu; u += G) {
+            const int n_att = first ? 260 : 256, n_f1 = 256, n_sgu = first ? 260 : 256, n_cf = first ? 4 : 0;
+            const int G = lgdim();
+            for (int u = lbid(); u < n_att + n_f1 + n_sgu + n_cf; u += G) {
                 KP k = kparams(); unsigned char* ws = k->ws;
                 if (u < n_att) {
                     const float* sink = k->in[I_SINK] + l * 8;
                     if (u < 256) { const int nb = u >> 1, kvh = u & 1; const int wlo = (nb > 0 ? 2 * (nb - 1) : 0), whi = (2 * (nb + 2) < 256 ? 2 * (nb + 2) : 256);
-
-#ifndef NO_ATT
-#ifdef ATT_REF
-                        for (int hh = 0; hh < 4; ++hh) attn_unit_ref(WSP(bf16, WS_Q), WSP(bf16, WS_K), WSP(bf16, WS_V), WSP(bf16, WS_O), sink, 128 * nb, 128 * nb, 4 * kvh + hh, wlo, whi);
-#else
-                        attn_unit(L, WSP(bf16, WS_Q), WSP(bf16, WS_K), WSP(bf16, WS_V), WSP(bf16, WS_O), sink, 128 * nb, 128 * nb, kvh, wlo, whi);
-#endif
-#endif
- }
-                    else { const int cu = u - 256;
-#ifndef NO_ATT
- attn_unit(L, WSP(bf16, WS_Q), WSP(bf16, WS_K), WSP(bf16, WS_V), WSP(bf16, WS_O), sink, NTOK + 128 * (cu >> 1), 0, cu & 1, 0, 0);
-#endif
- }
-                } else if (u < n_att + n_f1) { const int it = u - n_att;
-#ifndef NO_F1
- fft1_item(L, WSP(bf16, WS_F), WSP(bf16, WS_Y), WSP(const bf16, WS_W1), WSP(const float, WS_TW), it >> 1, it & 1);
-#endif
- }
-                else { const int ch = u - n_att - n_f1;
-
-#ifndef NO_SGU
-                    sgu_unit(L, WSP(bf16, WS_U), WSP(bf16, WS_G), WSP(bf16, WS_O), WSP(const bf16, WS_WS) + (size_t)l * 4 * 128 * 128, k->in[I_BSP] + l * 512, k->in[I_SLNG] + l * 256, k->in[I_SLNB] + l * 256, 128 * ch);
-#endif
- }
-            }
-        }
+                        attn_unit(L, WSP(bf16, WS_Q), WSP(bf16, WS_K), WSP(bf16, WS_V), WSP(bf16, WS_O), sink, 128 * nb, 128 * nb, kvh, wlo, whi); }
+                    else { const int cu = u - 256; attn_unit(L, WSP(bf16, WS_Q), WSP(bf16, WS_K), WSP(bf16, WS_V), WSP(bf16, WS_O), sink, NTOK + 128 * (cu >> 1), 0, cu & 1, 0, 0); }
+                } else if (u < n_att + n_f1) { const int it = u - n_att; fft1_item(L, WSP(bf16, WS_F), WSP(bf16, WS_Y), WSP(const bf16, WS_W1), WSP(const float, WS_TW), it >> 1, it & 1); }
+                else if (u < n_att + n_f1 + n_sgu) { const int su = u - n_att - n_f1, ch = su >> 1;
+                    sgu_unit(L, WSP(bf16, WS_U), WSP(bf16, WS_G), WSP(bf16, WS_O), WSP(const bf16, WS_WS) + (size_t)l * 4 * 128 * 128, k->in[I_BSP] + l * 512, k->in[I_SLNG] + l * 256, k->in[I_SLNB] + l * 256, 128 * ch, 2 * (su & 1)); }
+                else { const int cu = u - n_att - n_f1 - n_sgu, mh = cu >> 1, hc = cu & 1;
+                    fft2_item(L, WSP(bf16, WS_F) + (size_t)NTOK * 256, 32768, 256, WSP(const bf16, WS_WC), 128 * mh, 256 + 128 * mh, WSP(const bf16, WS_WFC) + (size_t)(l * 2 + 1) * 4 * 64 * 128, k->in[I_BFOUR] + l * 256, WSP(bf16, WS_O), NTOK + 128 * mh, 1, hc); }
+            }
         }
         GSYNC();
-        for (int rep_ = 0; rep_ < REP_PD; ++rep_) { if (rep_) GSYNC();
         {
-            const int n_f2 = first ? 260 : 256;
-            const int G = gridDim.x;
-            for (int u = blockIdx.x; u < n_f2; u += G) {
+            const int G = lgdim();
+            for (int u = lbid(); u < 256; u += G) {
                 KP k = kparams(); unsigned char* ws = k->ws;
-                const bf16* wfc_l = WSP(const bf16, WS_WFC) + (size_t)(l * 2 + 0) * 4 * 64 * 128; const bf16* wfc_c = WSP(const bf16, WS_WFC) + (size_t)(l * 2 + 1) * 4 * 64 * 128;
-                const float* bfo = k->in[I_BFOUR] + l * 256;
-                if (u < 256) { const int k1 = u >> 1, hc = u & 1;
-#ifndef NO_F2
- fft2_item(L, WSP(bf16, WS_Y) + (size_t)k1 * 512, 256, 65536, WSP(const bf16, WS_W2), 0, 128, wfc_l, bfo, WSP(bf16, WS_O), k1, 128, hc);
-#endif
- }
-                else { const int cu = u - 256, mh = cu >> 1, hc = cu & 1;
-#ifndef NO_F2
- fft2_item(L, WSP(bf16, WS_F) + (size_t)NTOK * 256, 32768, 256, WSP(const bf16, WS_WC), 128 * mh, 256 + 128 * mh, wfc_c, bfo, WSP(bf16, WS_O), NTOK + 128 * mh, 1, hc);
-#endif
- }
-            }
-        }
+                const int k1 = u >> 1, hc = u & 1;
+                fft2_item(L, WSP(bf16, WS_Y) + (size_t)k1 * 512, 256, 65536, WSP(const bf16, WS_W2), 0, 128, WSP(const bf16, WS_WFC) + (size_t)(l * 2 + 0) * 4 * 64 * 128, k->in[I_BFOUR] + l * 256, WSP(bf16, WS_O), k1, 128, hc);
+            }
+            if (first) {
+                __syncthreads();
+                KP k = kparams(); unsigned char* ws = k->ws;
+                const float* modl = WSP(const float, WS_MOD) + (size_t)l * 2 * 6144;
+                pg8::Gemm g{WSP(bf16, WS_O), WSP(bf16, WS_WOUT) + (size_t)l * 1024 * 1024, MROWS, DM, DM};
+                pg8::OrderC S{lgdim() - 4, 4, lbid()};
+                pg8::EpiY E{0};
+                pg8::gemm_phase<pg8::EpiY, pg8::OrderC, true, true>(L, g, S, E);
+            }
         }
         GSYNC();
         {
             KP k = kparams(); unsigned char* ws = k->ws;
             const float* modl = WSP(const float, WS_MOD) + (size_t)l * 2 * 6144;
-            pg8::Gemm g{WSP(bf16, WS_O), WSP(bf16, WS_WOUT) + (size_t)l * 1024 * 1024, Mrows, DM, DM};
-            pg8::OrderX S; S.init(Mrows, DM, gridDim.x, blockIdx.x, 0, 0);
-            pg8::EpiRes E{first ? k->in[I_X] : (const float*)k->out, k->out, modl + 2048, k->in[I_CTX], WSP(float, WS_XC), modl + 6144 + 2048, ALPHA_DN};
-            pg8::gemm_phase<pg8::EpiRes, pg8::OrderX, true, true>(L, g, S, E);
+            if (first) {
+                const int tid = ltid(), lane = tid & 63, w = tid >> 6, gw = lbid() * 8 + w, NGW = lgdim() * 8;
+                for (int r = gw; r < NCTX; r += NGW) { float* row = WSP(float, WS_XC) + (size_t)r * DM; bf16* hr = WSP(bf16, WS_H) + (size_t)(NTOK + r) * DM;
+                    ln_row(k->in[I_CTX] + (size_t)r * DM, row, k->in[I_LN1G] + l * DM, k->in[I_LN1B] + l * DM, hr, modl + 6144 + 3072, modl + 6144 + 4096, lane, hr, modl + 6144 + 2048); }
+            }
+            pg8::Gemm g{WSP(bf16, WS_O), WSP(bf16, WS_WOUT) + (size_t)l * 1024 * 1024, NTOK, DM, DM};
+            pg8::OrderX S; S.init(NTOK, DM, lgdim(), lbid(), 0, 0);
+            pg8::EpiY E{0};
+            pg8::gemm_phase<pg8::EpiY, pg8::OrderX, true, true>(L, g, S, E);
+        }
+        GSYNC();
+        {
+            if (first) {
+                KP k = kparams(); unsigned char* ws = k->ws;
+                pg8::Gemm g{WSP(bf16, WS_H), WSP(bf16, WS_WF1) + (size_t)l * 5632 * 1024, MROWS, 2 * DFF, DM};
+                pg8::OrderC S{0, 22, lbid()};
+                pg8::EpiSwiglu E{0};
+                pg8::gemm_phase<pg8::EpiSwiglu, pg8::OrderC, true, true>(L, g, S, E);
+            }
+            KP k = kparams(); unsigned char* ws = k->ws;
+            const int tid = ltid(), lane = tid & 63, w = tid >> 6, gw = lbid() * 8 + w, NGW = lgdim() * 8;
+            const float* modl = WSP(const float, WS_MOD) + (size_t)l * 2 * 6144;
+            for (int r = gw; r < NTOK; r += NGW) {
+                float* row = k->out + (size_t)r * DM; bf16* hr = WSP(bf16, WS_H) + (size_t)r * DM;
+                ln_row(first ? k->in[I_X] + (size_t)r * DM : (const float*)row, row, k->in[I_LN1G] + l * DM, k->in[I_LN1B] + l * DM, hr, modl + 3072, modl + 4096, lane, hr, modl + 2048);
+            }
         }
         GSYNC();
         {
             KP k = kparams(); unsigned char* ws = k->ws;
-            const int tid = threadIdx.x, lane = tid & 63, w = tid >> 6, gw = blockIdx.x * 8 + w, NGW = gridDim.x * 8;
-            const float* modl = WSP(const float, WS_MOD) + (size_t)l * 2 * 6144;
-            for (int r = gw; r < Mrows; r += NGW) {
-                const bool isc = r >= NTOK; const float* md = modl + (isc ? 6144 : 0);
-                float* row = isc ? WSP(float, WS_XC) + (size_t)(r - NTOK) * DM : k->out + (size_t)r * DM;
-                ln_row(row, row, k->in[I_LN1G] + l * DM, k->in[I_LN1B] + l * DM, WSP(bf16, WS_H) + (size_t)r * DM, md + 3072, md + 4096, lane);
-            }
-        }
-        GSYNC();
-        for (int rep_ = 0; rep_ < REP_PG; ++rep_) { if (rep_) GSYNC();
-        {
-            KP k = kparams(); unsigned char* ws = k->ws;
-            pg8::Gemm g{WSP(bf16, WS_H), WSP(bf16, WS_WF1) + (size_t)l * 5632 * 1024, Mrows, 2 * DFF, DM};
-            pg8::OrderX S; S.init(Mrows, 2 * DFF, gridDim.x, blockIdx.x, 0, 0);
-            pg8::EpiSwiglu E{WSP(bf16, WS_HMID), DFF};
-            pg8::gemm_phase<pg8::EpiSwiglu, pg8::OrderX, true, true>(L, g, S, E);
-        }
+            pg8::Gemm g{WSP(bf16, WS_H), WSP(bf16, WS_WF1) + (size_t)l * 5632 * 1024, NTOK, 2 * DFF, DM};
+            pg8::OrderS S; S.init(NTOK, 2 * DFF, first ? lgdim() - 4 : lgdim(), lbid());
+            pg8::EpiSwiglu E{0};
+            pg8::gemm_phase<pg8::EpiSwiglu, pg8::OrderS, true, true>(L, g, S, E);
+            if (first) {
+                __syncthreads();
+                const float* modl = WSP(const float, WS_MOD) + (size_t)l * 2 * 6144;
+                pg8::Gemm g2{WSP(bf16, WS_HMID), WSP(bf16, WS_WF2) + (size_t)l * 1024 * 2816, MROWS, DM, DFF};
+                pg8::OrderC S2{lgdim() - 4, 4, lbid()};
+                pg8::EpiY E2{0};
+                pg8::gemm_phase<pg8::EpiY, pg8::OrderC, true, true>(L, g2, S2, E2);
+            }
         }
         GSYNC();
         {
             KP k = kparams(); unsigned char* ws = k->ws;
             const float* modl = WSP(const float, WS_MOD) + (size_t)l * 2 * 6144;
-            pg8::Gemm g{WSP(bf16, WS_HMID), WSP(bf16, WS_WF2) + (size_t)l * 1024 * 2816, Mrows, DM, DFF};
-            pg8::OrderX S; S.init(Mrows, DM, gridDim.x, blockIdx.x, 0, 0);
-            pg8::EpiRes E{k->out, k->out, modl + 5120, WSP(float, WS_XC), WSP(float, WS_XC), modl + 6144 + 5120, ALPHA_DN};
-            pg8::gemm_phase<pg8::EpiRes, pg8::OrderX, true, true>(L, g, S, E);
+            if (first) {
+                const int tid = ltid(), lane = tid & 63, w = tid >> 6, gw = lbid() * 8 + w, NGW = lgdim() * 8;
+                const float* mdn = WSP(const float, WS_MOD) + (size_t)3 * 6144;
+                for (int r = gw; r < NCTX; r += NGW) { float* row = WSP(float, WS_XC) + (size_t)r * DM; bf16* hr = WSP(bf16, WS_H) + (size_t)(NTOK + r) * DM;
+                    ln_row(row, row, k->in[I_LN2G] + l * DM, k->in[I_LN2B] + l * DM, hr, mdn, mdn + 1024, lane, hr, modl + 6144 + 5120); }
+            }
+            pg8::Gemm g{WSP(bf16, WS_HMID), WSP(bf16, WS_WF2) + (size_t)l * 1024 * 2816, NTOK, DM, DFF};
+            pg8::OrderX S; S.init(NTOK, DM, lgdim(), lbid(), 0, 0);
+            pg8::EpiY E{0};
+            pg8::gemm_phase<pg8::EpiY, pg8::OrderX, true, true>(L, g, S, E);
         }
         GSYNC();
         {
             KP k = kparams(); unsigned char* ws = k->ws;
-            const int tid = threadIdx.x, lane = tid & 63, w = tid >> 6, gw = blockIdx.x * 8 + w, NGW = gridDim.x * 8;
-            for (int r = gw; r < Mrows; r += NGW) {
-                const bool isc = r >= NTOK; const float* mdn = WSP(const float, WS_MOD) + (size_t)2 * 6144 + (isc ? 6144 : 0);
-                float* row = isc ? WSP(float, WS_XC) + (size_t)(r - NTOK) * DM : k->out + (size_t)r * DM;
-                ln_row(row, row, k->in[I_LN2G] + l * DM, k->in[I_LN2B] + l * DM, first ? WSP(bf16, WS_H) + (size_t)r * DM : nullptr, mdn, mdn + 1024, lane);
+            const int tid = ltid(), lane = tid & 63, w = tid >> 6, gw = lbid() * 8 + w, NGW = lgdim() * 8;
+            const float* mdn = WSP(const float, WS_MOD) + (size_t)2 * 6144;
+            for (int r = gw; r < NTOK; r += NGW) {
+                float* row = k->out + (size_t)r * DM; bf16* hr = WSP(bf16, WS_H) + (size_t)r * DM;
+                ln_row(row, row, k->in[I_LN2G] + l * DM, k->in[I_LN2B] + l * DM, first ? hr : nullptr, mdn, mdn + 1024, lane, hr, WSP(const float, WS_MOD) + (size_t)l * 2 * 6144 + 5120);
             }
         }
         if (first) GSYNC();
```

Measured after the change: 1.376 ms. 3.8% less time.
